# Kernel tuning notes

Hardware: AMD Instinct MI355X
Metric: run time of the kernel (lower is better)

## Reference

```python
import math
import jax, jax.numpy as jnp
from jax import lax


D_MODEL = 2048
BATCH = 2
SEQ = 8192
DEPTH = 4

D_MIX = D_MODEL
S5_WIDTH = D_MIX // 4
S5_GROUP = 16
S5_GROUPS = S5_WIDTH // S5_GROUP
S5_STATE = 64
S5_DT_MIN = 1e-3
S5_DT_MAX = 1e-1
S5_EIG_CLIP = -1e-4
GDN_HEAD_DIM = 128
GDN_WIDTH = D_MIX // 2
GDN_HEADS = GDN_WIDTH // GDN_HEAD_DIM
GDN_CHUNK = 64
LRU_WIDTH = D_MIX - S5_WIDTH - GDN_WIDTH
LRU_BLOCKS = 8
LRU_BLOCK = LRU_WIDTH // LRU_BLOCKS
LRU_C = 8.0
CONV_WIDTH = 4
D_FF = ((8 * D_MODEL // 3 + 255) // 256) * 256
IN_SPLITS = (S5_WIDTH, 3 * GDN_WIDTH, GDN_WIDTH, GDN_HEADS, GDN_HEADS, LRU_WIDTH, LRU_WIDTH)
D_IN_PROJ = sum(IN_SPLITS)
LN_EPS = 1e-5
RMS_EPS = 1e-6
DEEPNORM_ALPHA = (2.0 * DEPTH) ** 0.25
DEEPNORM_BETA = (8.0 * DEPTH) ** -0.25
MACARON_WEIGHT = 0.5


def layer_norm(x, g, b):
    xf = x.astype(jnp.float32)
    mu = jnp.mean(xf, axis=-1, keepdims=True)
    xc = xf - mu
    var = jnp.mean(xc * xc, axis=-1, keepdims=True)
    return (xc * lax.rsqrt(var + LN_EPS) * g + b).astype(x.dtype)


def swiglu(x, w_gate, w_up, w_down):
    return (jax.nn.silu(x @ w_gate) * (x @ w_up)) @ w_down


def causal_depthwise_conv(x, w):
    k_width, seq = w.shape[0], x.shape[1]
    xp = jnp.pad(x, ((0, 0), (k_width - 1, 0), (0, 0)))
    y = xp[:, 0:seq] * w[0]
    for k in range(1, k_width):
        y = y + xp[:, k:k + seq] * w[k]
    return y


def linear_recurrence_combine(left, right):
    a_l, b_l = left
    a_r, b_r = right
    return a_l * a_r, a_r * b_l + b_r


def s5_mixer(u, lam_re, lam_im, b_re, b_im, c_re, c_im, d, log_step, w_glu, b_glu):
    bsz, seq, _ = u.shape
    uf = u.astype(jnp.float32).reshape(bsz, seq, S5_GROUPS, S5_GROUP)
    lam = lax.complex(jnp.minimum(lam_re.astype(jnp.float32), S5_EIG_CLIP), lam_im.astype(jnp.float32))
    dt = jnp.exp(log_step.astype(jnp.float32))[:, None]
    lam_bar = jnp.exp(lam * dt)
    b_mat = lax.complex(b_re.astype(jnp.float32), b_im.astype(jnp.float32))
    b_bar = ((lam_bar - 1.0) / lam)[..., None] * b_mat
    bu = jnp.einsum('blgp,gnp->blgn', uf.astype(jnp.complex64), b_bar)
    a = jnp.broadcast_to(lam_bar, bu.shape)
    _, h = lax.associative_scan(linear_recurrence_combine, (a, bu), axis=1)
    c_mat = lax.complex(c_re.astype(jnp.float32), c_im.astype(jnp.float32))
    y = jnp.einsum('blgn,gpn->blgp', h, c_mat).real + d.astype(jnp.float32).reshape(S5_GROUPS, S5_GROUP) * uf
    y = jax.nn.gelu(y.reshape(bsz, seq, S5_WIDTH))
    return y * jax.nn.sigmoid(y @ w_glu + b_glu)


def l2_normalize(x):
    return x * lax.rsqrt(jnp.sum(x * x, axis=-1, keepdims=True) + RMS_EPS)


def chunk_gated_delta_rule(q, k, v, g, beta):
    bsz, seq, heads, dk = q.shape
    dv = v.shape[-1]
    n_chunks = seq // GDN_CHUNK

    def to_chunks(t):
        return t.reshape(bsz, n_chunks, GDN_CHUNK, heads, -1).transpose(1, 0, 3, 2, 4)

    q, k, v = to_chunks(q), to_chunks(k), to_chunks(v)
    beta_c = beta.reshape(bsz, n_chunks, GDN_CHUNK, heads).transpose(1, 0, 3, 2)
    gc = jnp.cumsum(g.reshape(bsz, n_chunks, GDN_CHUNK, heads).transpose(1, 0, 3, 2), axis=-1)
    causal = jnp.tril(jnp.ones((GDN_CHUNK, GDN_CHUNK), dtype=bool))
    strict = jnp.tril(jnp.ones((GDN_CHUNK, GDN_CHUNK), dtype=bool), -1)
    decay = jnp.exp(jnp.where(causal, gc[..., :, None] - gc[..., None, :], -jnp.inf))
    k_beta = k * beta_c[..., None]
    v_beta = v * beta_c[..., None]
    m = jnp.where(strict, jnp.einsum('nbhid,nbhjd->nbhij', k_beta, k) * decay, 0.0)
    t_mat = jnp.eye(GDN_CHUNK, dtype=jnp.float32) + m
    rhs = jnp.concatenate([v_beta, k_beta * jnp.exp(gc)[..., None]], axis=-1)
    sol = lax.linalg.triangular_solve(t_mat, rhs, left_side=True, lower=True, unit_diagonal=True)
    u_val, w_val = sol[..., :dv], sol[..., dv:]
    qk = jnp.where(causal, jnp.einsum('nbhid,nbhjd->nbhij', q, k) * decay, 0.0)
    q_dec = q * jnp.exp(gc)[..., None]
    k_dec = k * jnp.exp(gc[..., -1:] - gc)[..., None]
    g_last = jnp.exp(gc[..., -1])

    def step(state, xs):
        u_i, w_i, qd_i, qk_i, kd_i, gl_i = xs
        v_new = u_i - jnp.einsum('bhck,bhkv->bhcv', w_i, state)
        o_i = jnp.einsum('bhck,bhkv->bhcv', qd_i, state) + jnp.einsum('bhij,bhjv->bhiv', qk_i, v_new)
        state = state * gl_i[..., None, None] + jnp.einsum('bhck,bhcv->bhkv', kd_i, v_new)
        return state, o_i

    state0 = jnp.zeros((bsz, heads, dk, dv), jnp.float32)
    _, o = lax.scan(step, state0, (u_val, w_val, q_dec, qk, k_dec, g_last))
    return o.transpose(1, 0, 3, 2, 4).reshape(bsz, seq, heads, dv)


def gdn_mixer(qkv, z, a_logit, b_logit, conv_w, a_log, dt_bias, norm_g):
    bsz, seq, _ = qkv.shape
    qkv = jax.nn.silu(causal_depthwise_conv(qkv, conv_w)).astype(jnp.float32)
    q, k, v = jnp.split(qkv, 3, axis=-1)
    heads_shape = (bsz, seq, GDN_HEADS, GDN_HEAD_DIM)
    q = l2_normalize(q.reshape(heads_shape)) * (GDN_HEAD_DIM ** -0.5)
    k = l2_normalize(k.reshape(heads_shape))
    v = v.reshape(heads_shape)
    beta = jax.nn.sigmoid(b_logit.astype(jnp.float32))
    g = -jnp.exp(a_log.astype(jnp.float32)) * jax.nn.softplus(a_logit.astype(jnp.float32) + dt_bias)
    o = chunk_gated_delta_rule(q, k, v, g, beta)
    o = o * lax.rsqrt(jnp.mean(o * o, axis=-1, keepdims=True) + RMS_EPS) * norm_g
    o = o * jax.nn.silu(z.astype(jnp.float32).reshape(heads_shape))
    return o.reshape(bsz, seq, GDN_WIDTH)


def rglru_mixer(xb, gate, conv_w, conv_b, w_a, b_a, w_x, b_x, lam):
    bsz, seq, _ = xb.shape
    xc = (causal_depthwise_conv(xb, conv_w) + conv_b).astype(jnp.float32)
    xh = xc.reshape(bsz, seq, LRU_BLOCKS, LRU_BLOCK)
    r = jax.nn.sigmoid(jnp.einsum('blhi,hij->blhj', xh, w_a).reshape(bsz, seq, LRU_WIDTH) + b_a)
    i = jax.nn.sigmoid(jnp.einsum('blhi,hij->blhj', xh, w_x).reshape(bsz, seq, LRU_WIDTH) + b_x)
    log_a = -LRU_C * r * jax.nn.softplus(-lam.astype(jnp.float32))
    a = jnp.exp(log_a)
    bt = jnp.sqrt(-jnp.expm1(2.0 * log_a)) * (i * xc)
    _, h = lax.associative_scan(linear_recurrence_combine, (a, bt), axis=1)
    return h * jax.nn.gelu(gate.astype(jnp.float32))


def setup_inputs(seed: int = 0) -> dict:
    key = jax.random.key(seed)
    keys = jax.random.split(key, 64)
    counter = [0]

    def nk():
        counter[0] += 1
        return keys[counter[0]]

    def normal(shape, scale):
        return jax.random.normal(nk(), shape, jnp.float32) * scale

    def uniform(shape, lo, hi):
        return jax.random.uniform(nk(), shape, jnp.float32, lo, hi)

    L = DEPTH
    inp = {}
    inp['x'] = normal((BATCH, SEQ, D_MODEL), 1.0)
    inp['ffn1_w_gate'] = normal((L, D_MODEL, D_FF), D_MODEL ** -0.5)
    inp['ffn1_w_up'] = normal((L, D_MODEL, D_FF), D_MODEL ** -0.5)
    inp['ffn1_w_down'] = normal((L, D_FF, D_MODEL), DEEPNORM_BETA * D_FF ** -0.5)
    inp['ln1_g'] = 1.0 + normal((L, D_MODEL), 0.02)
    inp['ln1_b'] = normal((L, D_MODEL), 0.02)
    inp['w_in'] = normal((L, D_MODEL, D_IN_PROJ), D_MODEL ** -0.5)
    n_idx = jnp.arange(S5_STATE, dtype=jnp.float32)
    inp['s5_lambda_re'] = -0.5 + normal((L, S5_GROUPS, S5_STATE), 0.01)
    inp['s5_lambda_im'] = math.pi * n_idx + normal((L, S5_GROUPS, S5_STATE), 0.01)
    inp['s5_b_re'] = normal((L, S5_GROUPS, S5_STATE, S5_GROUP), (2.0 * S5_GROUP) ** -0.5)
    inp['s5_b_im'] = normal((L, S5_GROUPS, S5_STATE, S5_GROUP), (2.0 * S5_GROUP) ** -0.5)
    inp['s5_c_re'] = normal((L, S5_GROUPS, S5_GROUP, S5_STATE), S5_STATE ** -0.5)
    inp['s5_c_im'] = normal((L, S5_GROUPS, S5_GROUP, S5_STATE), S5_STATE ** -0.5)
    inp['s5_d'] = normal((L, S5_WIDTH), 1.0)
    inp['s5_log_step'] = uniform((L, S5_GROUPS), math.log(S5_DT_MIN), math.log(S5_DT_MAX))
    inp['s5_w_glu'] = normal((L, S5_WIDTH, S5_WIDTH), S5_WIDTH ** -0.5)
    inp['s5_b_glu'] = normal((L, S5_WIDTH), 0.02)
    inp['gdn_conv_w'] = normal((L, CONV_WIDTH, 3 * GDN_WIDTH), CONV_WIDTH ** -0.5)
    inp['gdn_a_log'] = jnp.log(uniform((L, GDN_HEADS), 1.0, 16.0))
    dt = jnp.exp(uniform((L, GDN_HEADS), math.log(1e-3), math.log(1e-1)))
    inp['gdn_dt_bias'] = dt + jnp.log(-jnp.expm1(-dt))
    inp['gdn_norm_g'] = 1.0 + normal((L, GDN_HEAD_DIM), 0.02)
    inp['lru_conv_w'] = normal((L, CONV_WIDTH, LRU_WIDTH), CONV_WIDTH ** -0.5)
    inp['lru_conv_b'] = normal((L, LRU_WIDTH), 0.02)
    inp['lru_w_a'] = normal((L, LRU_BLOCKS, LRU_BLOCK, LRU_BLOCK), LRU_BLOCK ** -0.5)
    inp['lru_b_a'] = normal((L, LRU_WIDTH), 0.02)
    inp['lru_w_x'] = normal((L, LRU_BLOCKS, LRU_BLOCK, LRU_BLOCK), LRU_BLOCK ** -0.5)
    inp['lru_b_x'] = normal((L, LRU_WIDTH), 0.02)
    a0 = uniform((L, LRU_WIDTH), 0.9, 0.999) ** (1.0 / LRU_C)
    inp['lru_lambda'] = jnp.log(a0) - jnp.log1p(-a0)
    inp['w_out'] = normal((L, D_MIX, D_MODEL), DEEPNORM_BETA * D_MIX ** -0.5)
    inp['ln2_g'] = 1.0 + normal((L, D_MODEL), 0.02)
    inp['ln2_b'] = normal((L, D_MODEL), 0.02)
    inp['ffn2_w_gate'] = normal((L, D_MODEL, D_FF), D_MODEL ** -0.5)
    inp['ffn2_w_up'] = normal((L, D_MODEL, D_FF), D_MODEL ** -0.5)
    inp['ffn2_w_down'] = normal((L, D_FF, D_MODEL), DEEPNORM_BETA * D_FF ** -0.5)
    inp['ln3_g'] = 1.0 + normal((L, D_MODEL), 0.02)
    inp['ln3_b'] = normal((L, D_MODEL), 0.02)
    return inp


def reference(x, ffn1_w_gate, ffn1_w_up, ffn1_w_down, ln1_g, ln1_b, w_in,
              s5_lambda_re, s5_lambda_im, s5_b_re, s5_b_im, s5_c_re, s5_c_im, s5_d, s5_log_step,
              s5_w_glu, s5_b_glu, gdn_conv_w, gdn_a_log, gdn_dt_bias, gdn_norm_g,
              lru_conv_w, lru_conv_b, lru_w_a, lru_b_a, lru_w_x, lru_b_x, lru_lambda,
              w_out, ln2_g, ln2_b, ffn2_w_gate, ffn2_w_up, ffn2_w_down, ln3_g, ln3_b):
    split_points = []
    acc = 0
    for size in IN_SPLITS[:-1]:
        acc += size
        split_points.append(acc)
    for l in range(DEPTH):
        x = layer_norm(DEEPNORM_ALPHA * x + MACARON_WEIGHT * swiglu(x, ffn1_w_gate[l], ffn1_w_up[l], ffn1_w_down[l]),
                       ln1_g[l], ln1_b[l])
        proj = x @ w_in[l]
        s5_u, gdn_qkv, gdn_z, gdn_a, gdn_b, lru_x, lru_gate = jnp.split(proj, split_points, axis=-1)
        y_s5 = s5_mixer(s5_u, s5_lambda_re[l], s5_lambda_im[l], s5_b_re[l], s5_b_im[l], s5_c_re[l], s5_c_im[l],
                        s5_d[l], s5_log_step[l], s5_w_glu[l], s5_b_glu[l])
        y_gdn = gdn_mixer(gdn_qkv, gdn_z, gdn_a, gdn_b, gdn_conv_w[l], gdn_a_log[l], gdn_dt_bias[l], gdn_norm_g[l])
        y_lru = rglru_mixer(lru_x, lru_gate, lru_conv_w[l], lru_conv_b[l], lru_w_a[l], lru_b_a[l],
                            lru_w_x[l], lru_b_x[l], lru_lambda[l])
        mixed = jnp.concatenate([y_s5, y_gdn, y_lru], axis=-1) @ w_out[l]
        x = layer_norm(DEEPNORM_ALPHA * x + mixed.astype(x.dtype), ln2_g[l], ln2_b[l])
        x = layer_norm(DEEPNORM_ALPHA * x + MACARON_WEIGHT * swiglu(x, ffn2_w_gate[l], ffn2_w_up[l], ffn2_w_down[l]),
                       ln3_g[l], ln3_b[l])
    return x
```

## Files before the change

### kernel.hip

```cpp
#include <hip/hip_runtime.h>
#include <cstdio>
#include <cstdint>

#define LAS __attribute__((address_space(3)))
#define GAS __attribute__((address_space(1)))
typedef unsigned short bf16_t;
typedef short bf16x8 __attribute__((ext_vector_type(8)));
typedef float f32x4 __attribute__((ext_vector_type(4)));
typedef float f32x2 __attribute__((ext_vector_type(2)));
typedef unsigned u32x4 __attribute__((ext_vector_type(4)));
typedef unsigned u32x2 __attribute__((ext_vector_type(2)));

constexpr int D_MODEL = 2048, BATCH = 2, SEQ = 8192, DEPTH = 4, M_TOK = BATCH * SEQ;
constexpr int D_FF = 5632, S5_W = 512, S5_G = 32, S5_P = 16, S5_N = 64;
constexpr int GDN_W = 1024, GDN_H = 8, GDN_D = 128, CH = 64, NCH = SEQ / CH  , NCHT = BATCH * NCH  ;
constexpr int LRU_W = 512;
constexpr int D_IN = 5648;
constexpr int N_IN_PAD = 5888;
constexpr float LN_EPS = 1e-5f, RMS_EPS = 1e-6f;
constexpr float DN_ALPHA = 1.6817928305074290f;

__device__ __forceinline__ unsigned cvt_pk_bf16(float lo, float hi) { unsigned r; asm volatile("v_cvt_pk_bf16_f32 %0, %1, %2" : "=v"(r) : "v"(lo), "v"(hi)); return r; }
__device__ __forceinline__ unsigned f2bf(float f) { unsigned u = __builtin_bit_cast(unsigned, f); return (u + 0x7fffu + ((u >> 16) & 1u)) >> 16; }
__device__ __forceinline__ float bf2f(unsigned h) { return __builtin_bit_cast(float, h << 16); }
__device__ __forceinline__ float bflo(unsigned w) { return __builtin_bit_cast(float, w << 16); }
__device__ __forceinline__ float bfhi(unsigned w) { return __builtin_bit_cast(float, w & 0xffff0000u); }
__device__ __forceinline__ float rcpf_(float x) { return __builtin_amdgcn_rcpf(x); }
__device__ __forceinline__ float rsqf_(float x) { return __builtin_amdgcn_rsqf(x); }
__device__ __forceinline__ float sqrtf_(float x) { return __builtin_amdgcn_sqrtf(x); }
__device__ __forceinline__ float sigmoidf_(float x) { return rcpf_(1.0f + __expf(-x)); }
__device__ __forceinline__ float siluf_(float x) { return x * rcpf_(1.0f + __expf(-x)); }
__device__ __forceinline__ float gelu_tanh(float x) { const float u = 0.7978845608028654f * (x + 0.044715f * x * x * x); return x * rcpf_(1.0f + __expf(-2.0f * u)); }
__device__ __forceinline__ float log1p_small(float e) { return e < 0.01f ? e * (1.0f - e * (0.5f - e * (1.0f / 3.0f))) : __logf(1.0f + e); }
__device__ __forceinline__ float softplusf_(float x) { return fmaxf(x, 0.f) + log1p_small(__expf(-fabsf(x))); }
__device__ __forceinline__ float expm1_neg(float z) {
    return fabsf(z) < 0.1f ? z * (1.0f + z * (0.5f + z * ((1.0f / 6.0f) + z * ((1.0f / 24.0f) + z * (1.0f / 120.0f))))) : __expf(z) - 1.0f; }
__device__ __forceinline__ float wave_sum(float v) {
#pragma unroll
    for (int o = 1; o < 64; o <<= 1) v += __shfl_xor(v, o);
    return v;
}

namespace pg8 {
constexpr int BM = 256, BK = 64, HALF = 128, HTB = HALF * BK * 2, STAGE_BYTES = 8 * HTB, NXCD = 8, WGM = 8;
__host__ __device__ __forceinline__ int lds_byte(int r, int c) { const int st = (r >> 4) * 2 + (c >> 5), rr = r & 15, cc = c & 31, ob = rr * 64 + cc * 2; return st * 1024 + (ob ^ (((ob >> 9) & 1) << 5)); }
__host__ __device__ __forceinline__ void stage_rc(int b, int& R, int& C) { const int st = b / 1024, sb = b % 1024, swz = sb ^ (((sb >> 9) & 1) << 5); R = (st >> 1) * 16 + swz / 64; C = (st & 1) * 32 + (swz % 64) / 2; }
__host__ __device__ __forceinline__ int perm32(int rho) { const int n = rho >> 4, i = rho & 15; return 8 * (i >> 2) + 4 * n + (i & 3); }

struct Unit { int pm, pn; };

struct GeoStd {
    const char* A; const char* B; int lda, ldb, K;
    __device__ __forceinline__ int nt() const { return K / BK; }
    __device__ __forceinline__ int a_voff(int R, int C) const { return (R * lda + C) * 2; }
    __device__ __forceinline__ int b_voff(int R, int C) const { return (R * ldb + C) * 2; }
    __device__ __forceinline__ long a_hstep() const { return (long)HALF * lda * 2; }
    __device__ __forceinline__ long b_hstep() const { return (long)HALF * ldb * 2; }
    __device__ __forceinline__ const char* a_base(const Unit& u) const { return A + (size_t)u.pm * BM * lda * 2; }
    __device__ __forceinline__ const char* b_base(const Unit& u) const { return B + (size_t)u.pn * BM * ldb * 2; }
};

struct StaticOrder {
    int nM, nN, nwg, G, c;
    __device__ void init(int M, int N, int G_, int c_) { nM = M / BM; nN = N / BM; nwg = nM * nN; G = G_; c = c_; }
    __device__ bool next(int i, Unit& u) const {
        if (c < 0) return false;
        const long L = (long)i * G + c; if (L >= nwg) return false;
        int wgid = (int)L; { const int q = nwg / NXCD, r = nwg % NXCD, xcd = wgid % NXCD, off = wgid / NXCD; wgid = (xcd < r ? xcd * (q + 1) : r * (q + 1) + (xcd - r) * q) + off; }
        const int nig = WGM * nN, gid = wgid / nig, fm = gid * WGM, gsz = (nM - fm) < WGM ? (nM - fm) : WGM;
        u.pm = fm + ((wgid % nig) % gsz); u.pn = (wgid % nig) / gsz; return true;
    }
};
struct GroupOrder {
    int nunits, per, G, c;
    __device__ bool next(int i, Unit& u) const { if (c < 0) return false; const long L = (long)i * G + c; if (L >= nunits) return false; u.pm = (int)L / per; u.pn = (int)L % per; return true; }
};

template <class Geo, class Epi, class Sched, bool ALIGN_EPI>
__device__ __forceinline__ void gemm_phase(LAS unsigned char* lds, int wave_id, const Geo& g, const Sched& S, const Epi& E) {
    int tid = threadIdx.x; asm volatile("" : "+v"(tid));
    const int wid = __builtin_amdgcn_readfirstlane(tid >> 6), lane = tid & 63, wr = wid >> 2, wc = wid & 3, fr = lane & 15, fq = lane >> 4;
    const int nt = g.nt();
    int voffA[2], voffB[2];
#pragma unroll
    for (int i = 0; i < 2; ++i) { int R, C; stage_rc(tid * 16 + i * 8192, R, C); const int Rb = Epi::PERM ? ((R & ~31) + perm32(R & 31)) : R;
        voffA[i] = g.a_voff(R, C); voffB[i] = g.b_voff(Rb, C); }
    const long kstep = (long)(BK * 2);
    const long hstepA = g.a_hstep(), hstepB = g.b_hstep();
    const unsigned ldsw = (unsigned)wid * 1024u;
    const int aoff = lds_byte(wr * 64 + fr, fq * 8), boff = lds_byte(wc * 32 + fr, fq * 8);
#define PG8_SA(b, h) (((b) * 2 + (h)) * HTB)
#define PG8_SB(b, h) ((4 + (b) * 2 + (h)) * HTB)
#define PG8_STAGE(bufoff, gbase, voff) do { _Pragma("unroll") for (int _i = 0; _i < 2; ++_i) \
        __builtin_amdgcn_global_load_lds((const unsigned*)((const char*)(gbase) + (voff)[_i]), (LAS unsigned*)(lds + (bufoff) + ldsw + _i * 8192), 16, 0, 0); } while (0)
#define PG8_LDA(dst, b, h) do { _Pragma("unroll") for (int m = 0; m < 4; ++m) _Pragma("unroll") for (int k = 0; k < 2; ++k) dst[m][k] = *(const LAS bf16x8*)(lds + PG8_SA(b, h) + aoff + m * 2048 + k * 1024); } while (0)
#define PG8_LDB(dst, b, h) do { _Pragma("unroll") for (int n = 0; n < 2; ++n) _Pragma("unroll") for (int k = 0; k < 2; ++k) dst[n][k] = *(const LAS bf16x8*)(lds + PG8_SB(b, h) + boff + n * 2048 + k * 1024); } while (0)
#define PG8_MMA(ai, bj, At, Bt) do { __builtin_amdgcn_s_setprio(1); _Pragma("unroll") for (int m = 0; m < 4; ++m) _Pragma("unroll") for (int n = 0; n < 2; ++n) _Pragma("unroll") for (int k = 0; k < 2; ++k) \
        acc[ai][bj][m][n] = __builtin_amdgcn_mfma_f32_16x16x32_bf16(Bt[n][k], At[m][k], acc[ai][bj][m][n], 0, 0, 0); __builtin_amdgcn_s_setprio(0); } while (0)
#define PG8_WAIT_V(n) asm volatile("s_waitcnt vmcnt(" #n ")" ::: "memory")
#define PG8_WAIT_L(n) asm volatile("s_waitcnt lgkmcnt(" #n ")" ::: "memory")
#define PG8_BAR __builtin_amdgcn_s_barrier()
#define PG8_SCHED __builtin_amdgcn_sched_barrier(0)
    Unit cur, nxt; int ui = 0;
    if (!S.next(0, cur)) return;
    f32x4 acc[2][2][4][2];
#pragma unroll
    for (int a = 0; a < 2; ++a)
#pragma unroll
        for (int b = 0; b < 2; ++b)
#pragma unroll
            for (int m = 0; m < 4; ++m)
#pragma unroll
                for (int n = 0; n < 2; ++n) acc[a][b][m][n] = (f32x4){0.f, 0.f, 0.f, 0.f};
    bf16x8 At[4][2], B0[2][2], B1[2][2];
    const char* cA = g.a_base(cur); const char* cB = g.b_base(cur);
    PG8_STAGE(PG8_SB(0, 0), cB, voffB); PG8_STAGE(PG8_SB(0, 1), cB + hstepB, voffB); PG8_STAGE(PG8_SA(0, 0), cA, voffA); PG8_STAGE(PG8_SA(0, 1), cA + hstepA, voffA);
    if (wr == 1) PG8_BAR;
    PG8_WAIT_V(2); PG8_BAR;
    PG8_STAGE(PG8_SB(1, 0), cB + kstep, voffB); PG8_STAGE(PG8_SA(1, 0), cA + kstep, voffA); PG8_STAGE(PG8_SB(1, 1), cB + hstepB + kstep, voffB);
    PG8_WAIT_V(6); PG8_BAR;
    for (;;) {
        const bool has_next = S.next(ui + 1, nxt);
        const char* nA = has_next ? g.a_base(nxt) : cA; const char* nB = has_next ? g.b_base(nxt) : cB;
        for (int t = 0; t < nt; t += 2) {
            const bool last = (t == nt - 2);
            const char* a1 = cA + (long)(t + 1) * kstep;
            const char* a2 = last ? nA : cA + (long)(t + 2) * kstep; const char* b2 = last ? nB : cB + (long)(t + 2) * kstep;
            const char* a3 = a2 + kstep; const char* b3 = b2 + kstep;
            PG8_LDB(B0, 0, 0); PG8_LDB(B1, 0, 1); PG8_SCHED; PG8_LDA(At, 0, 0); PG8_STAGE(PG8_SA(1, 1), a1 + hstepA, voffA);
            PG8_WAIT_V(8); PG8_WAIT_L(0); PG8_BAR; PG8_MMA(0, 0, At, B0); PG8_MMA(0, 1, At, B1); PG8_BAR; PG8_SCHED;
            PG8_LDA(At, 0, 1); PG8_STAGE(PG8_SB(0, 0), b2, voffB); PG8_STAGE(PG8_SB(0, 1), b2 + hstepB, voffB); PG8_STAGE(PG8_SA(0, 0), a2, voffA);
            PG8_WAIT_V(8); PG8_WAIT_L(0); PG8_BAR; PG8_MMA(1, 0, At, B0); PG8_MMA(1, 1, At, B1); PG8_BAR; PG8_SCHED;
            PG8_LDB(B0, 1, 0); PG8_LDB(B1, 1, 1); PG8_SCHED; PG8_LDA(At, 1, 0); PG8_STAGE(PG8_SA(0, 1), a2 + hstepA, voffA);
            PG8_WAIT_V(8); PG8_WAIT_L(0); PG8_BAR; PG8_MMA(0, 0, At, B0); PG8_MMA(0, 1, At, B1); PG8_BAR; PG8_SCHED;
            PG8_LDA(At, 1, 1); PG8_STAGE(PG8_SB(1, 0), b3, voffB); PG8_STAGE(PG8_SB(1, 1), b3 + hstepB, voffB); PG8_STAGE(PG8_SA(1, 0), a3, voffA);
            PG8_WAIT_V(8); PG8_WAIT_L(0); PG8_BAR; PG8_MMA(1, 0, At, B0); PG8_MMA(1, 1, At, B1); PG8_BAR; PG8_SCHED;
        }
        if constexpr (ALIGN_EPI) { if (wr == 0) PG8_BAR; }
        {
            Unit ue = cur; int fr_e = fr, fq_e = fq; asm volatile("" : "+s"(ue.pm), "+s"(ue.pn), "+v"(fr_e), "+v"(fq_e));
            E(acc, ue, wr, wc, fr_e, fq_e); }
        if (!has_next) break;
#pragma unroll
        for (int a = 0; a < 2; ++a)
#pragma unroll
            for (int b = 0; b < 2; ++b)
#pragma unroll
                for (int m = 0; m < 4; ++m)
#pragma unroll
                    for (int n = 0; n < 2; ++n) acc[a][b][m][n] = (f32x4){0.f, 0.f, 0.f, 0.f};
        cur = nxt; cA = nA; cB = nB; ++ui;
        if constexpr (ALIGN_EPI) { if (wr == 1) PG8_BAR; }
    }
    PG8_WAIT_V(0);
    if constexpr (!ALIGN_EPI) { if (wr == 0) PG8_BAR; }
    PG8_BAR;
#undef PG8_SA
#undef PG8_SB
#undef PG8_STAGE
#undef PG8_LDA
#undef PG8_LDB
#undef PG8_MMA
#undef PG8_WAIT_V
#undef PG8_WAIT_L
#undef PG8_BAR
#undef PG8_SCHED
}
}

using pg8::Unit;
struct EpiSwiGLU {
    static constexpr bool PERM = true;
    bf16_t* H;
    __device__ __forceinline__ void operator()(const f32x4 (&acc)[2][2][4][2], const Unit& u, int wr, int wc, int fr, int fq) const {
        const int row0 = u.pm * 256 + wr * 64 + fr, col0 = u.pn * 128 + wc * 32 + 8 * fq;
#pragma unroll
        for (int ai = 0; ai < 2; ++ai)
#pragma unroll
            for (int m = 0; m < 4; ++m) {
                bf16_t* rowp = H + (size_t)(row0 + ai * 128 + m * 16) * D_FF + col0;
                const f32x4 g0 = acc[ai][0][m][0], g1 = acc[ai][0][m][1], u0 = acc[ai][1][m][0], u1 = acc[ai][1][m][1];
                u32x4 w;
                w.x = cvt_pk_bf16(siluf_(g0[0]) * u0[0], siluf_(g0[1]) * u0[1]); w.y = cvt_pk_bf16(siluf_(g0[2]) * u0[2], siluf_(g0[3]) * u0[3]);
                w.z = cvt_pk_bf16(siluf_(g1[0]) * u1[0], siluf_(g1[1]) * u1[1]); w.w = cvt_pk_bf16(siluf_(g1[2]) * u1[2], siluf_(g1[3]) * u1[3]);
                *(u32x4*)rowp = w;
            }
    }
};
struct EpiResid {
    static constexpr bool PERM = false;
    const float* res; float* out; float scale;
    __device__ __forceinline__ void operator()(const f32x4 (&acc)[2][2][4][2], const Unit& u, int wr, int wc, int fr, int fq) const {
        const int row0 = u.pm * 256 + wr * 64 + fr, col0 = u.pn * 256 + wc * 32 + 4 * fq;
#pragma unroll
        for (int ai = 0; ai < 2; ++ai)
#pragma unroll
            for (int m = 0; m < 4; ++m) {
                const size_t off = (size_t)(row0 + ai * 128 + m * 16) * D_MODEL + col0;
#pragma unroll
                for (int bj = 0; bj < 2; ++bj)
#pragma unroll
                    for (int n = 0; n < 2; ++n) { const f32x4 r = *(const f32x4*)(res + off + bj * 128 + n * 16); *(f32x4*)(out + off + bj * 128 + n * 16) = r * DN_ALPHA + acc[ai][bj][m][n] * scale; }
            }
    }
};
struct EpiInproj {
    static constexpr bool PERM = true;
    bf16_t *U5, *QKV, *Z, *LX, *LG; float* AB;
    __device__ __forceinline__ void operator()(const f32x4 (&acc)[2][2][4][2], const Unit& u, int wr, int wc, int fr, int fq) const {
        const int row0 = u.pm * 256 + wr * 64 + fr;
        const int pn = u.pn;
#pragma unroll
        for (int ai = 0; ai < 2; ++ai)
#pragma unroll
            for (int m = 0; m < 4; ++m) {
                const int row = row0 + ai * 128 + m * 16;
#pragma unroll
                for (int bj = 0; bj < 2; ++bj) {
                    const int c = pn * 256 + bj * 128 + wc * 32 + 8 * fq;
                    const f32x4 v0 = acc[ai][bj][m][0], v1 = acc[ai][bj][m][1];
                    if (pn == 22) {
                        if (bj == 0 && wc == 0 && fq < 2) { float* p = AB + (size_t)row * 16 + 8 * fq; *(f32x4*)p = v0; *(f32x4*)(p + 4) = v1; }
                    } else {
                        u32x4 w; w.x = cvt_pk_bf16(v0[0], v0[1]); w.y = cvt_pk_bf16(v0[2], v0[3]); w.z = cvt_pk_bf16(v1[0], v1[1]); w.w = cvt_pk_bf16(v1[2], v1[3]);
                        bf16_t* p;
                        if (pn < 2) { const int g = c >> 4, hf = c & 8; p = U5 + ((size_t)g * M_TOK + row) * 16 + hf; }
                        else if (pn < 14) p = QKV + (size_t)row * 3072 + (c - 512);
                        else if (pn < 18) p = Z + (size_t)row * 1024 + (c - 3584);
                        else if (pn < 20) p = LX + (size_t)row * 512 + (c - 4608);
                        else p = LG + (size_t)row * 512 + (c - 5120);
                        *(u32x4*)p = w;
                    }
                }
            }
    }
};
struct EpiS5S {
    static constexpr bool PERM = false;
    float* S;
    __device__ __forceinline__ void operator()(const f32x4 (&acc)[2][2][4][2], const Unit& u, int wr, int wc, int fr, int fq) const {
        const int g = u.pm, row0 = wr * 64 + fr, col0 = wc * 32 + 4 * fq;
#pragma unroll
        for (int ai = 0; ai < 2; ++ai)
#pragma unroll
            for (int m = 0; m < 4; ++m) { float* p = S + ((size_t)g * NCHT + row0 + ai * 128 + m * 16) * 128 + col0;
#pragma unroll
                for (int n = 0; n < 2; ++n) *(f32x4*)(p + n * 16) = acc[ai][0][m][n]; }
    }
};
struct EpiS5Intra {
    static constexpr bool PERM = false;
    float* Y;
    __device__ __forceinline__ void operator()(const f32x4 (&acc)[2][2][4][2], const Unit& u, int wr, int wc, int fr, int fq) const {
        const int g = u.pm, j = u.pn, row0 = wr * 64 + fr;
#pragma unroll
        for (int ai = 0; ai < 2; ++ai)
#pragma unroll
            for (int m = 0; m < 4; ++m) { const int bc = row0 + ai * 128 + m * 16;
#pragma unroll
                for (int bj = 0; bj < 2; ++bj)
#pragma unroll
                    for (int n = 0; n < 2; ++n) { const int col = j * 256 + bj * 128 + wc * 32 + 16 * n + 4 * fq, t = col >> 4, p = col & 15;
                        *(f32x4*)(Y + ((size_t)bc * CH + t) * S5_W + g * 16 + p) = acc[ai][bj][m][n]; }
            }
    }
};
struct EpiS5Inter {
    static constexpr bool PERM = false;
    const float* Y; const bf16_t* U5; const float* dvec; bf16_t* YACT;
    __device__ __forceinline__ void operator()(const f32x4 (&acc)[2][2][4][2], const Unit& u, int wr, int wc, int fr, int fq) const {
        const int g = u.pm, j = u.pn, row0 = wr * 64 + fr;
#pragma unroll
        for (int ai = 0; ai < 2; ++ai)
#pragma unroll
            for (int m = 0; m < 4; ++m) { const int bc = row0 + ai * 128 + m * 16;
#pragma unroll
                for (int bj = 0; bj < 2; ++bj)
#pragma unroll
                    for (int n = 0; n < 2; ++n) { const int col = j * 256 + bj * 128 + wc * 32 + 16 * n + 4 * fq, t = col >> 4, p = col & 15;
                        const size_t tok = (size_t)bc * CH + t; const int ch = g * 16 + p;
                        const f32x4 y0 = *(const f32x4*)(Y + tok * S5_W + ch);
                        const u32x2 uu = *(const u32x2*)(U5 + ((size_t)g * M_TOK + tok) * 16 + p);
                        const f32x4 d0 = *(const f32x4*)(dvec + ch);
                        const f32x4 a0 = acc[ai][bj][m][n];
                        const float o0 = gelu_tanh(a0[0] + y0[0] + d0[0] * bflo(uu.x)), o1 = gelu_tanh(a0[1] + y0[1] + d0[1] * bfhi(uu.x));
                        const float o2 = gelu_tanh(a0[2] + y0[2] + d0[2] * bflo(uu.y)), o3 = gelu_tanh(a0[3] + y0[3] + d0[3] * bfhi(uu.y));
                        u32x2 w; w.x = cvt_pk_bf16(o0, o1); w.y = cvt_pk_bf16(o2, o3);
                        *(u32x2*)(YACT + tok * S5_W + ch) = w; }
                asm volatile("" ::: "memory");
            }
    }
};
struct EpiGLU {
    static constexpr bool PERM = true;
    const bf16_t* YACT; const float* bglu; bf16_t* CAT;
    __device__ __forceinline__ void operator()(const f32x4 (&acc)[2][2][4][2], const Unit& u, int wr, int wc, int fr, int fq) const {
        const int row0 = u.pm * 256 + wr * 64 + fr;
#pragma unroll
        for (int ai = 0; ai < 2; ++ai)
#pragma unroll
            for (int m = 0; m < 4; ++m) { const size_t row = (size_t)(row0 + ai * 128 + m * 16);
#pragma unroll
                for (int bj = 0; bj < 2; ++bj) { const int col = u.pn * 256 + bj * 128 + wc * 32 + 8 * fq;
                    const u32x4 yy = *(const u32x4*)(YACT + row * S5_W + col);
                    const f32x4 b0 = *(const f32x4*)(bglu + col), b1 = *(const f32x4*)(bglu + col + 4);
                    const f32x4 a0 = acc[ai][bj][m][0] + b0, a1 = acc[ai][bj][m][1] + b1;
                    u32x4 w;
                    w.x = cvt_pk_bf16(bflo(yy.x) * sigmoidf_(a0[0]), bfhi(yy.x) * sigmoidf_(a0[1])); w.y = cvt_pk_bf16(bflo(yy.y) * sigmoidf_(a0[2]), bfhi(yy.y) * sigmoidf_(a0[3]));
                    w.z = cvt_pk_bf16(bflo(yy.z) * sigmoidf_(a1[0]), bfhi(yy.z) * sigmoidf_(a1[1])); w.w = cvt_pk_bf16(bflo(yy.w) * sigmoidf_(a1[2]), bfhi(yy.w) * sigmoidf_(a1[3]));
                    *(u32x4*)(CAT + row * D_MODEL + col) = w; }
            }
    }
};
struct EpiLRU {
    static constexpr bool PERM = true;
    const bf16_t* XC; const float *ba, *bx, *lam; float *LA, *LB;
    __device__ __forceinline__ void operator()(const f32x4 (&acc)[2][2][4][2], const Unit& u, int wr, int wc, int fr, int fq) const {
        const int row0 = u.pm * 256 + wr * 64 + fr, ch = u.pn * 128 + wc * 32 + 8 * fq;
        float sp[8], bav[8], bxv[8];
#pragma unroll
        for (int e = 0; e < 8; ++e) { sp[e] = -8.0f * softplusf_(-lam[ch + e]); bav[e] = ba[ch + e]; bxv[e] = bx[ch + e]; }
#pragma unroll
        for (int ai = 0; ai < 2; ++ai)
#pragma unroll
            for (int m = 0; m < 4; ++m) { const size_t row = (size_t)(row0 + ai * 128 + m * 16);
                const u32x4 xx = *(const u32x4*)(XC + row * LRU_W + ch);
                float xc[8] = {bflo(xx.x), bfhi(xx.x), bflo(xx.y), bfhi(xx.y), bflo(xx.z), bfhi(xx.z), bflo(xx.w), bfhi(xx.w)};
                float av[8], bv[8];
#pragma unroll
                for (int e = 0; e < 8; ++e) { const float ra = acc[ai][0][m][e >> 2][e & 3] + bav[e], rx = acc[ai][1][m][e >> 2][e & 3] + bxv[e];
                    const float r = sigmoidf_(ra), ig = sigmoidf_(rx), la = sp[e] * r; av[e] = __expf(la); bv[e] = sqrtf_(fmaxf(-expm1_neg(2.0f * la), 0.f)) * (ig * xc[e]); }
                *(f32x4*)(LA + row * LRU_W + ch) = (f32x4){av[0], av[1], av[2], av[3]}; *(f32x4*)(LA + row * LRU_W + ch + 4) = (f32x4){av[4], av[5], av[6], av[7]};
                *(f32x4*)(LB + row * LRU_W + ch) = (f32x4){bv[0], bv[1], bv[2], bv[3]}; *(f32x4*)(LB + row * LRU_W + ch + 4) = (f32x4){bv[4], bv[5], bv[6], bv[7]};
            }
    }
};

#define XB_TMO      128
#define XB_XCNT(j)  (256  + 64 * (j))
#define XB_XSUB(j)  (1280 + 64 * (j))
#define XB_XGEN(j)  (2304 + 64 * (j))
#define XB_TOP      3328
#define XB_TOPGEN   3392
#define XCD_BAR_WORDS 3456
#define XB_SPIN_CAP (1u << 22)
__device__ __forceinline__ unsigned xb_ld(unsigned* p)              { return __hip_atomic_load(p, __ATOMIC_RELAXED, __HIP_MEMORY_SCOPE_AGENT); }
__device__ __forceinline__ unsigned xb_add(unsigned* p, unsigned v) { return __hip_atomic_fetch_add(p, v, __ATOMIC_RELAXED, __HIP_MEMORY_SCOPE_AGENT); }
__device__ __forceinline__ unsigned xb_xcc_id() { return (unsigned)__builtin_amdgcn_s_getreg((3 << 11) | 20) & 0xFu; }
#define XB_SPIN(cond, bar) do { unsigned _sp = 0; while (cond) { __builtin_amdgcn_s_sleep(1); \
    if ((++_sp & 255u) == 0u) { if (xb_ld(&(bar)[XB_TMO])) break; if (_sp > XB_SPIN_CAP) { atomicAdd(&(bar)[XB_TMO], 1u); break; } } } } while (0)
struct XcdBarrier { unsigned* bar; unsigned x; volatile LAS unsigned* st; };
__device__ __forceinline__ XcdBarrier xcd_barrier_post(unsigned* bar, volatile LAS unsigned* st) {
    XcdBarrier b; b.bar = bar; b.x = xb_xcc_id(); b.st = st;
    if (threadIdx.x == 0) (void)xb_add(&bar[XB_XCNT(b.x)], 1u);
    return b;
}
__device__ __forceinline__ void xcd_barrier_complete(unsigned* bar, unsigned x, unsigned& nloc, unsigned& nx) {
    const unsigned G = gridDim.x * gridDim.y * gridDim.z;
    unsigned sum, cnt, mine, sp = 0u;
    for (;;) {
        sum = 0u; cnt = 0u; mine = 0u;
#pragma unroll
        for (unsigned j = 0; j < 16; ++j) { const unsigned c = xb_ld(&bar[XB_XCNT(j)]); sum += c; cnt += (c > 0u) ? 1u : 0u; mine = (j == x) ? c : mine; }
        if (sum == G) break;
        __builtin_amdgcn_s_sleep(1);
        if ((++sp & 255u) == 0u) { if (xb_ld(&bar[XB_TMO])) break; if (sp > XB_SPIN_CAP) { atomicAdd(&bar[XB_TMO], 1u); break; } }
    }
    nloc = mine > 0u ? mine : 1u; nx = cnt > 0u ? cnt : 1u;
}
__device__ __forceinline__ void xcd_barrier(const XcdBarrier& b) {
    asm volatile("s_waitcnt vmcnt(0)" ::: "memory");
    __syncthreads();
    if (threadIdx.x == 0) {
        unsigned* bar = b.bar; unsigned bx = b.x;
        __builtin_amdgcn_s_waitcnt(0);
        unsigned nloc = b.st[0], nx = b.st[1];
        if (nloc == 0u) { xcd_barrier_complete(bar, bx, nloc, nx); b.st[0] = nloc; b.st[1] = nx; }
        const unsigned old = xb_add(&bar[XB_XSUB(bx)], 1u);
        const unsigned gen = old / nloc;
        if (old + 1u == (gen + 1u) * nloc) {
            __builtin_amdgcn_fence(__ATOMIC_RELEASE, "agent");
            asm volatile("s_waitcnt vmcnt(0)" ::: "memory");
            const unsigned og = xb_add(&bar[XB_TOP], 1u);
            const unsigned tg = og / nx;
            if (og + 1u == (tg + 1u) * nx) xb_add(&bar[XB_TOPGEN], 1u);
            else XB_SPIN(xb_ld(&bar[XB_TOPGEN]) == tg, bar);
            __builtin_amdgcn_fence(__ATOMIC_ACQUIRE, "agent");
            xb_add(&bar[XB_XGEN(bx)], 1u);
            asm volatile("s_waitcnt vmcnt(0)" ::: "memory");
        } else {
            XB_SPIN(xb_ld(&bar[XB_XGEN(bx)]) == gen, bar);
            __builtin_amdgcn_fence(__ATOMIC_ACQUIRE, "agent");
            asm volatile("s_waitcnt vmcnt(0)" ::: "memory");
        }
    }
    __syncthreads();
}

constexpr size_t al256(size_t x) { return (x + 255) & ~(size_t)255; }
constexpr size_t WS_CTL = 0, CTL_BYTES = 1u << 20;
constexpr size_t SZ_WGU = (size_t)2 * D_FF * D_MODEL * 2, SZ_WD = (size_t)D_MODEL * D_FF * 2, SZ_WIN = (size_t)N_IN_PAD * D_MODEL * 2, SZ_WOUT = (size_t)D_MODEL * D_MODEL * 2;
constexpr size_t WS_WGU1 = WS_CTL + CTL_BYTES, WS_WGU2 = WS_WGU1 + SZ_WGU, WS_WD1 = WS_WGU2 + SZ_WGU, WS_WD2 = WS_WD1 + SZ_WD, WS_WIN = WS_WD2 + SZ_WD, WS_WOUT = WS_WIN + SZ_WIN;
constexpr size_t WS_WGLU = WS_WOUT + SZ_WOUT, WS_WLRU = WS_WGLU + (size_t)512 * 512 * 2;
constexpr size_t WS_KTAB = WS_WLRU + (size_t)1024 * 512 * 2;
constexpr size_t WS_PTAB = WS_KTAB + (size_t)32 * 16 * 128 * 16 * 2;
constexpr size_t WS_QTAB = WS_PTAB + (size_t)32 * 256 * 1024 * 2;
constexpr size_t WS_XN = WS_QTAB + (size_t)32 * 1024 * 256 * 2;
constexpr size_t WS_H = WS_XN + (size_t)M_TOK * D_MODEL * 2;
constexpr size_t WS_U5 = WS_H + (size_t)M_TOK * D_FF * 2;
constexpr size_t WS_QKV = WS_U5 + (size_t)M_TOK * 512 * 2;
constexpr size_t WS_Z = WS_QKV + (size_t)M_TOK * 3072 * 2;
constexpr size_t WS_AB = WS_Z + (size_t)M_TOK * 1024 * 2;
constexpr size_t WS_LX = WS_AB + (size_t)M_TOK * 16 * 4;
constexpr size_t WS_LG = WS_LX + (size_t)M_TOK * 512 * 2;
constexpr size_t WS_XC = WS_LG + (size_t)M_TOK * 512 * 2;
constexpr int NUNIT = BATCH * GDN_H * NCH;
constexpr size_t WS_GU = WS_XC + (size_t)M_TOK * 512 * 2;
constexpr size_t WS_GW = WS_GU + (size_t)NUNIT * 64 * 128 * 4;
constexpr size_t WS_GQD = WS_GW + (size_t)NUNIT * 16384;
constexpr size_t WS_GKD = WS_GQD + (size_t)NUNIT * 16384;
constexpr size_t WS_GQK = WS_GKD + (size_t)NUNIT * 16384;
constexpr size_t WS_GL = WS_GQK + (size_t)NUNIT * 8192;
constexpr size_t WS_GO = WS_GL + al256((size_t)NUNIT * 4);
constexpr size_t WS_S5S = WS_GO + (size_t)M_TOK * 1024 * 4;
constexpr size_t WS_HEXT = WS_S5S + (size_t)32 * 256 * 128 * 4;
constexpr size_t WS_YIN = WS_HEXT + (size_t)32 * 256 * 256 * 2;
constexpr size_t WS_YACT = WS_YIN + (size_t)M_TOK * 512 * 4;
constexpr size_t WS_LA = WS_YACT + (size_t)M_TOK * 512 * 2;
constexpr size_t WS_LB = WS_LA + (size_t)M_TOK * 512 * 4;
constexpr size_t WS_CA = WS_LB + (size_t)M_TOK * 512 * 4;
constexpr size_t WS_CB = WS_CA + (size_t)NCHT * 512 * 4;
constexpr size_t WS_CIN = WS_CB + (size_t)NCHT * 512 * 4;
constexpr size_t WS_CAT = WS_CIN + (size_t)NCHT * 512 * 4;
constexpr size_t WS_END = WS_CAT + (size_t)M_TOK * D_MODEL * 2;
constexpr int CW_BAR = 4096;

constexpr int RING_BYTES = 131072, LDSCTL_OFF = RING_BYTES, MISC_OFF = LDSCTL_OFF + 320, LDS_BYTES = 147456;
constexpr int NWAVES = 8;

struct Params { const float* in[36]; float* out; unsigned char* ws; };
typedef const __attribute__((address_space(4))) unsigned char* kptr_t;
__device__ __forceinline__ kptr_t karg_base() { kptr_t k = (kptr_t)__builtin_amdgcn_kernarg_segment_ptr(); asm volatile("" : "+s"(k)); return k; }
__device__ __forceinline__ const float* KIN(int i) { return *(const float* const __attribute__((address_space(4)))*)(karg_base() + 8 * i); }
__device__ __forceinline__ float* KOUT() { return *(float* const __attribute__((address_space(4)))*)(karg_base() + 8 * 36); }
__device__ __forceinline__ unsigned char* KWS() { return *(unsigned char* const __attribute__((address_space(4)))*)(karg_base() + 8 * 37); }
struct Frame {
    LAS unsigned char* lds; int tid, lane, wave, G, bid;
    __device__ __forceinline__ int gw() const { return bid * NWAVES + wave; }
    __device__ __forceinline__ int ngw() const { return G * NWAVES; }
    __device__ __forceinline__ int gt() const { return bid * (NWAVES * 64) + tid; }
    __device__ __forceinline__ int ngt() const { return G * NWAVES * 64; }
};
#define LDS_WAIT() asm volatile("s_waitcnt lgkmcnt(0)" ::: "memory")
__device__ __forceinline__ Frame fresh(const Frame& F0) { Frame F = F0; int w = F0.wave; asm volatile("" : "+s"(w)); int ln = (int)__builtin_amdgcn_mbcnt_hi(~0u, __builtin_amdgcn_mbcnt_lo(~0u, 0u)); asm volatile("" : "+v"(ln));
    F.wave = w; F.lane = ln; F.tid = w * 64 + ln;
    int b = blockIdx.x, g = gridDim.x; asm volatile("" : "+s"(b), "+s"(g)); F.bid = b; F.G = g; return F; }

struct MapId { __device__ __forceinline__ int operator()(int n) const { return n; } };
struct MapGU { int half; __device__ __forceinline__ int operator()(int n) const { return 256 * (n >> 7) + 128 * half + (n & 127); } };
struct MapIn { __device__ __forceinline__ int operator()(int n) const { return n < 4608 ? n : (n < 4624 ? 5632 + (n - 4608) : n - 16); } };
template <int K, int N, class Map>
__device__ __forceinline__ void transpose_item(const float* W, bf16_t* WT, LAS float* scr, int item, int lane, const Map map) {
    const int nblk = (N + 31) >> 5, kb = item / nblk, nb = item - kb * nblk, k0 = 64 * kb, n0 = 32 * nb;
    const int nn = n0 + (lane & 31); const bool nok = nn < N;
#pragma unroll 8
    for (int i = 0; i < 32; ++i) { const int kk = 2 * i + (lane >> 5); scr[kk * 33 + (lane & 31)] = nok ? W[(size_t)(k0 + kk) * N + nn] : 0.f; }
    LDS_WAIT(); asm volatile("" ::: "memory");
    const int c = lane & 7;
#pragma unroll
    for (int j = 0; j < 4; ++j) { const int n = (lane >> 3) + 8 * j; const LAS float* s = scr + (8 * c) * 33 + n;
        u32x4 o; o.x = cvt_pk_bf16(s[0 * 33], s[1 * 33]); o.y = cvt_pk_bf16(s[2 * 33], s[3 * 33]); o.z = cvt_pk_bf16(s[4 * 33], s[5 * 33]); o.w = cvt_pk_bf16(s[6 * 33], s[7 * 33]);
        if (n0 + n < N) *(u32x4*)(WT + (size_t)map(n0 + n) * K + k0 + 8 * c) = o; }
    LDS_WAIT(); asm volatile("" ::: "memory");
}
__device__ __forceinline__ void cplx_pow(float lre, float lim, float dt, int d, float& zr, float& zi) {
    const float mag = __expf((float)d * lre * dt);
    const double rev = (double)d * ((double)dt * (double)lim) * 0.15915494309189535;
    const float r = (float)(rev - rint(rev));
    zr = mag * __builtin_amdgcn_cosf(r); zi = mag * __builtin_amdgcn_sinf(r);
}
__device__ __forceinline__ void s5_coef(float lre, float lim, float dt, float& cr, float& ci) {
    const float a = lre * dt; const double rev = ((double)dt * (double)lim) * 0.15915494309189535; const float r = (float)(rev - rint(rev));
    const float cb = __builtin_amdgcn_cosf(r), sb = __builtin_amdgcn_sinf(r), sh = __builtin_amdgcn_sinf(0.5f * r);
    const float er = expm1_neg(a) * cb - 2.0f * sh * sh, ei = __expf(a) * sb;
    const float den = rcpf_(lre * lre + lim * lim);
    cr = (er * lre + ei * lim) * den; ci = (ei * lre - er * lim) * den;
}
__device__ __forceinline__ void phase_convert(const Frame& F, int l) {
    unsigned char* ws = KWS();
    LAS float* scr = (LAS float*)(F.lds + F.wave * 8448);
    const int gw = F.gw(), NGW = F.ngw();
    constexpr int I_GU = (D_MODEL / 64) * (D_FF / 32), I_DN = (D_FF / 64) * (D_MODEL / 32), I_IN = (D_MODEL / 64) * ((D_IN + 31) / 32), I_OUT = (D_MODEL / 64) * (D_MODEL / 32), I_GLU = (512 / 64) * (512 / 32);
    constexpr int NITEMS = 4 * I_GU + 2 * I_DN + I_IN + I_OUT + I_GLU;
    const size_t oGU = (size_t)l * D_MODEL * D_FF, oIN = (size_t)l * D_MODEL * D_IN, oOUT = (size_t)l * D_MODEL * D_MODEL, oGLU = (size_t)l * 512 * 512;
    for (int it = gw; it < NITEMS; it += NGW) {
        int r = it;
        if (r < I_GU) { transpose_item<D_MODEL, D_FF>(KIN(1) + oGU, (bf16_t*)(ws + WS_WGU1), scr, r, F.lane, MapGU{0}); continue; } r -= I_GU;
        if (r < I_GU) { transpose_item<D_MODEL, D_FF>(KIN(2) + oGU, (bf16_t*)(ws + WS_WGU1), scr, r, F.lane, MapGU{1}); continue; } r -= I_GU;
        if (r < I_DN) { transpose_item<D_FF, D_MODEL>(KIN(3) + oGU, (bf16_t*)(ws + WS_WD1), scr, r, F.lane, MapId{}); continue; } r -= I_DN;
        if (r < I_GU) { transpose_item<D_MODEL, D_FF>(KIN(31) + oGU, (bf16_t*)(ws + WS_WGU2), scr, r, F.lane, MapGU{0}); continue; } r -= I_GU;
        if (r < I_GU) { transpose_item<D_MODEL, D_FF>(KIN(32) + oGU, (bf16_t*)(ws + WS_WGU2), scr, r, F.lane, MapGU{1}); continue; } r -= I_GU;
        if (r < I_DN) { transpose_item<D_FF, D_MODEL>(KIN(33) + oGU, (bf16_t*)(ws + WS_WD2), scr, r, F.lane, MapId{}); continue; } r -= I_DN;
        if (r < I_IN) { transpose_item<D_MODEL, D_IN>(KIN(6) + oIN, (bf16_t*)(ws + WS_WIN), scr, r, F.lane, MapIn{}); continue; } r -= I_IN;
        if (r < I_OUT) { transpose_item<D_MODEL, D_MODEL>(KIN(28) + oOUT, (bf16_t*)(ws + WS_WOUT), scr, r, F.lane, MapId{}); continue; } r -= I_OUT;
        transpose_item<512, 512>(KIN(15) + oGLU, (bf16_t*)(ws + WS_WGLU), scr, r, F.lane, MapId{});
    }
    const int gt = F.gt(), NGT = F.ngt();
    { const float* wa = KIN(23) + (size_t)l * 8 * 64 * 64; const float* wx = KIN(25) + (size_t)l * 8 * 64 * 64; bf16_t* WL = (bf16_t*)(ws + WS_WLRU);
      for (int idx = gt; idx < 1024 * 512; idx += NGT) { const int row = idx >> 9, k = idx & 511, pn = row >> 8, bj = (row >> 7) & 1, j = row & 127, c = 128 * pn + j, h = c >> 6;
          float v = 0.f; if ((k >> 6) == h) v = (bj ? wx : wa)[(h * 64 + (k & 63)) * 64 + (c & 63)];
          WL[idx] = (bf16_t)f2bf(v); } }
    const float* lre_ = KIN(7) + l * 2048; const float* lim_ = KIN(8) + l * 2048; const float* bre = KIN(9) + (size_t)l * 32768; const float* bim = KIN(10) + (size_t)l * 32768;
    const float* cre = KIN(11) + (size_t)l * 32768; const float* cim = KIN(12) + (size_t)l * 32768; const float* lstep = KIN(14) + l * 32;
    { bf16_t* KT = (bf16_t*)(ws + WS_KTAB);
      for (int idx = gt; idx < 32 * 16 * 128 * 16; idx += NGT) { const int g = idx >> 15, p = (idx >> 11) & 15, e = (idx >> 4) & 127, q = idx & 15;
          float acc = 0.f;
          if (e < 64) { const int d = 63 - e; const float dt = __expf(lstep[g]);
              for (int n = 0; n < 64; ++n) { const float lre = fminf(lre_[g * 64 + n], -1e-4f), lim = lim_[g * 64 + n];
                  float zr, zi, cr, ci; cplx_pow(lre, lim, dt, d, zr, zi); s5_coef(lre, lim, dt, cr, ci);
                  const float br = bre[(g * 64 + n) * 16 + q], bi = bim[(g * 64 + n) * 16 + q];
                  const float bbr = cr * br - ci * bi, bbi = cr * bi + ci * br;
                  const float wr_ = zr * bbr - zi * bbi, wi_ = zr * bbi + zi * bbr;
                  const float c_r = cre[(g * 16 + p) * 64 + n], c_i = cim[(g * 16 + p) * 64 + n];
                  acc += c_r * wr_ - c_i * wi_; } }
          KT[idx] = (bf16_t)f2bf(acc); } }
    { bf16_t* PT = (bf16_t*)(ws + WS_PTAB);
      for (int idx = gt; idx < 32 * 128 * 1024; idx += NGT) { const int g = idx >> 17, r = (idx >> 10) & 127, k = idx & 1023, n = r >> 1, ri = r & 1, s = k >> 4, q = k & 15;
          const float dt = __expf(lstep[g]); const float lre = fminf(lre_[g * 64 + n], -1e-4f), lim = lim_[g * 64 + n];
          float zr, zi, cr, ci; cplx_pow(lre, lim, dt, 63 - s, zr, zi); s5_coef(lre, lim, dt, cr, ci);
          const float br = bre[(g * 64 + n) * 16 + q], bi = bim[(g * 64 + n) * 16 + q];
          const float bbr = cr * br - ci * bi, bbi = cr * bi + ci * br;
          const float v = ri ? (zr * bbi + zi * bbr) : (zr * bbr - zi * bbi);
          PT[((size_t)g * 256 + r) * 1024 + k] = (bf16_t)f2bf(v); } }
    { bf16_t* QT = (bf16_t*)(ws + WS_QTAB);
      for (int idx = gt; idx < 32 * 1024 * 256; idx += NGT) { const int g = idx >> 18, row = (idx >> 8) & 1023, r = idx & 255, t = row >> 4, p = row & 15;
          float v = 0.f;
          if (r < 128) { const int n = r >> 1, ri = r & 1; const float dt = __expf(lstep[g]); const float lre = fminf(lre_[g * 64 + n], -1e-4f), lim = lim_[g * 64 + n];
              float zr, zi; cplx_pow(lre, lim, dt, t + 1, zr, zi);
              const float c_r = cre[(g * 16 + p) * 64 + n], c_i = cim[(g * 16 + p) * 64 + n];
              v = ri ? -(c_r * zi + c_i * zr) : (c_r * zr - c_i * zi); }
          QT[idx] = (bf16_t)f2bf(v); } }
}
__device__ __forceinline__ void phase_x_to_bf16(const Frame& F, const float* x, bf16_t* XN) {
    const size_t n8 = (size_t)M_TOK * D_MODEL / 8;
    for (size_t i = F.gt(); i < n8; i += F.ngt()) { const f32x4 a = *(const f32x4*)(x + i * 8), b = *(const f32x4*)(x + i * 8 + 4);
        u32x4 w; w.x = cvt_pk_bf16(a[0], a[1]); w.y = cvt_pk_bf16(a[2], a[3]); w.z = cvt_pk_bf16(b[0], b[1]); w.w = cvt_pk_bf16(b[2], b[3]); *(u32x4*)(XN + i * 8) = w; }
}
__device__ __forceinline__ void phase_ln(const Frame& F, float* X, const float* gam, const float* bet, bf16_t* XN) {
    f32x4 gv[8], bv[8];
#pragma unroll
    for (int j = 0; j < 8; ++j) { gv[j] = *(const f32x4*)(gam + 4 * F.lane + 256 * j); bv[j] = *(const f32x4*)(bet + 4 * F.lane + 256 * j); }
    for (int m = F.gw(); m < M_TOK; m += F.ngw()) {
        float* xr = X + (size_t)m * D_MODEL + 4 * F.lane; f32x4 v[8]; float s = 0.f;
#pragma unroll
        for (int j = 0; j < 8; ++j) { v[j] = *(const f32x4*)(xr + 256 * j); s += (v[j][0] + v[j][1]) + (v[j][2] + v[j][3]); }
        const float mean = wave_sum(s) * (1.f / D_MODEL); float s2 = 0.f;
#pragma unroll
        for (int j = 0; j < 8; ++j) { v[j] = v[j] - mean; s2 += (v[j][0] * v[j][0] + v[j][1] * v[j][1]) + (v[j][2] * v[j][2] + v[j][3] * v[j][3]); }
        const float rstd = rsqf_(wave_sum(s2) * (1.f / D_MODEL) + LN_EPS);
        bf16_t* xo = XN + (size_t)m * D_MODEL + 4 * F.lane;
#pragma unroll
        for (int j = 0; j < 8; ++j) { const f32x4 o = v[j] * rstd * gv[j] + bv[j]; *(f32x4*)(xr + 256 * j) = o;
            u32x2 w; w.x = cvt_pk_bf16(o[0], o[1]); w.y = cvt_pk_bf16(o[2], o[3]); *(u32x2*)(xo + 256 * j) = w; }
    }
}

__device__ __forceinline__ void phase_lru_conv(const Frame& F, const bf16_t* LX, const float* cw, const float* cb, bf16_t* XC) {
    const int nitems = M_TOK * 64;
    for (int it = F.gt(); it < nitems; it += F.ngt()) {
        const int row = it >> 6, c8 = (it & 63) * 8, t = row & (SEQ - 1);
        float acc[8];
#pragma unroll
        for (int e = 0; e < 8; ++e) acc[e] = cb[c8 + e];
#pragma unroll
        for (int k = 0; k < 4; ++k) { const int dt_ = 3 - k; if (t - dt_ >= 0) {
                const u32x4 xx = *(const u32x4*)(LX + (size_t)(row - dt_) * LRU_W + c8);
                const f32x4 w0 = *(const f32x4*)(cw + k * LRU_W + c8), w1 = *(const f32x4*)(cw + k * LRU_W + c8 + 4);
                acc[0] += w0[0] * bflo(xx.x); acc[1] += w0[1] * bfhi(xx.x); acc[2] += w0[2] * bflo(xx.y); acc[3] += w0[3] * bfhi(xx.y);
                acc[4] += w1[0] * bflo(xx.z); acc[5] += w1[1] * bfhi(xx.z); acc[6] += w1[2] * bflo(xx.w); acc[7] += w1[3] * bfhi(xx.w); } }
        u32x4 w; w.x = cvt_pk_bf16(acc[0], acc[1]); w.y = cvt_pk_bf16(acc[2], acc[3]); w.z = cvt_pk_bf16(acc[4], acc[5]); w.w = cvt_pk_bf16(acc[6], acc[7]);
        *(u32x4*)(XC + (size_t)row * LRU_W + c8) = w;
    }
}
__device__ __forceinline__ void phase_lru_p1(const Frame& F, const float* LA, const float* LB, float* CA, float* CB) {
    for (int it = F.gt(); it < NCHT * LRU_W; it += F.ngt()) {
        const int bc = it >> 9, ch = it & 511; const size_t base = (size_t)bc * CH * LRU_W + ch;
        float A = 1.f, B = 0.f;
#pragma unroll 8
        for (int t = 0; t < CH; ++t) { const float a = LA[base + (size_t)t * LRU_W], b = LB[base + (size_t)t * LRU_W]; B = a * B + b; A *= a; }
        CA[it] = A; CB[it] = B;
    }
}
__device__ __forceinline__ void phase_lru_p2(const Frame& F, const float* CA, const float* CB, float* CIN) {
    const int it = F.gt();
    if (it < BATCH * LRU_W) { const int b = it >> 9, ch = it & 511; float h = 0.f;
        for (int c0 = 0; c0 < NCH; c0 += 16) { float av[16], bv[16];
#pragma unroll
            for (int k = 0; k < 16; ++k) { const int o = (b * NCH + c0 + k) * LRU_W + ch; av[k] = CA[o]; bv[k] = CB[o]; }
#pragma unroll
            for (int k = 0; k < 16; ++k) { const int o = (b * NCH + c0 + k) * LRU_W + ch; CIN[o] = h; h = av[k] * h + bv[k]; } } }
}
__device__ __forceinline__ void phase_lru_p3(const Frame& F, const float* LA, const float* LB, const float* CIN, const bf16_t* LG, bf16_t* CAT) {
    for (int it = F.gt(); it < NCHT * LRU_W; it += F.ngt()) {
        const int bc = it >> 9, ch = it & 511; const size_t row0 = (size_t)bc * CH;
        float h = CIN[it];
#pragma unroll 8
        for (int t = 0; t < CH; ++t) { const size_t row = row0 + t; h = LA[row * LRU_W + ch] * h + LB[row * LRU_W + ch];
            const float gt_ = bf2f(LG[row * LRU_W + ch]); CAT[row * D_MODEL + 1536 + ch] = (bf16_t)f2bf(h * gelu_tanh(gt_)); }
    }
}

__device__ __forceinline__ void phase_s5_carry(int tix, const float* lre_, const float* lim_, const float* lstep, const float* S5S, bf16_t* HEXT) {
    if (tix < 0 || tix >= BATCH * 32 * 64) return;
    const int b = tix >> 11, g = (tix >> 6) & 31, n = tix & 63;
    const float dt = __expf(lstep[g]); const float lre = fminf(lre_[g * 64 + n], -1e-4f), lim = lim_[g * 64 + n];
    float ar, ai; cplx_pow(lre, lim, dt, 64, ar, ai);
    float hr = 0.f, hi = 0.f;
    for (int c0 = 0; c0 < NCH; c0 += 16) {
        f32x2 sv[16];
#pragma unroll
        for (int k = 0; k < 16; ++k) sv[k] = *(const f32x2*)(S5S + ((size_t)g * NCHT + b * NCH + c0 + k) * 128 + 2 * n);
#pragma unroll
        for (int k = 0; k < 16; ++k) { const size_t rowi = (size_t)g * NCHT + b * NCH + c0 + k;
            *(unsigned*)(HEXT + rowi * 256 + 2 * n) = cvt_pk_bf16(hr, hi); *(unsigned*)(HEXT + rowi * 256 + 128 + 2 * n) = 0u;
            const float nr = ar * hr - ai * hi + sv[k][0], ni = ar * hi + ai * hr + sv[k][1]; hr = nr; hi = ni; } }
}

__device__ __forceinline__ int fragoff(int m, int k, int KS) { const int idx = k & 31, g = (idx & 15) >> 2, j = (idx & 3) + 4 * (idx >> 4); return ((((m >> 4) * KS + (k >> 5)) * 64) + 16 * g + (m & 15)) * 8 + j; }
__device__ __forceinline__ bf16x8 ldsfrag(LAS unsigned char* lds, int base, int stride, int row0, int k0, int lane) { return *(const LAS bf16x8*)(lds + base + (row0 + (lane & 15)) * stride + (k0 + 8 * (lane >> 4)) * 2); }
constexpr int GP_QS = 0, GP_KS = 18432, GP_VT = 36864, GP_KBT = 57344, GP_ST = 77824, GP_TB = 110592, GP_MISC = 120832, GP_TMP = GP_MISC + 1024;
__device__ __forceinline__ void gdn_prep_unit(const Frame& F, int l, int unit) {
    unsigned char* ws = KWS(); LAS unsigned char* lds = F.lds;
    const int tid = F.tid, lane = F.lane, wave = F.wave;
    const int c = unit & (NCH - 1), bh = unit >> 7, h = bh & 7, b = bh >> 3, t0 = c * CH; const size_t tok0 = (size_t)b * SEQ + t0;
    const bf16_t* QKV = (const bf16_t*)(ws + WS_QKV); const float* AB = (const float*)(ws + WS_AB);
    LAS float* gcs = (LAS float*)(lds + GP_MISC); LAS float* betas = gcs + 64; LAS float* egs = gcs + 128; LAS float* egls = gcs + 192;
    LAS float* Mf = (LAS float*)(lds + GP_ST); LAS float* Xf = (LAS float*)(lds + GP_KS); LAS float* Tmp = (LAS float*)(lds + GP_TMP);
    if (wave == 0) {
        const float al = AB[(tok0 + lane) * 16 + h], bl = AB[(tok0 + lane) * 16 + 8 + h];
        float g = -__expf(KIN(18)[l * 8 + h]) * softplusf_(al + KIN(19)[l * 8 + h]);
#pragma unroll
        for (int o = 1; o < 64; o <<= 1) { const float t = __shfl_up(g, o); if (lane >= o) g += t; }
        const float glast = __shfl(g, 63);
        gcs[lane] = g; betas[lane] = sigmoidf_(bl); egs[lane] = __expf(g); egls[lane] = __expf(glast - g);
        if (lane == 0) ((float*)(ws + WS_GL))[unit] = __expf(glast);
    }
    __syncthreads();
    {
        const float* convw = KIN(17) + (size_t)l * 4 * 3072;
        float cw[3][4][2];
#pragma unroll
        for (int sg = 0; sg < 3; ++sg)
#pragma unroll
            for (int k = 0; k < 4; ++k) { const f32x2 w = *(const f32x2*)(convw + k * 3072 + sg * 1024 + h * 128 + 2 * lane); cw[sg][k][0] = w[0]; cw[sg][k][1] = w[1]; }
        float xw[3][3][2];
        const int i0 = wave * 8;
#pragma unroll
        for (int j = 0; j < 3; ++j) { const int tt = t0 + i0 - 3 + j;
#pragma unroll
            for (int sg = 0; sg < 3; ++sg) { unsigned v = 0u; if (tt >= 0) v = *(const unsigned*)(QKV + ((size_t)b * SEQ + tt) * 3072 + sg * 1024 + h * 128 + 2 * lane); xw[sg][j][0] = bflo(v); xw[sg][j][1] = bfhi(v); } }
#pragma unroll
        for (int ii = 0; ii < 8; ++ii) { const int i = i0 + ii; float y[3][2];
#pragma unroll
            for (int sg = 0; sg < 3; ++sg) { const unsigned v = *(const unsigned*)(QKV + (tok0 + i) * 3072 + sg * 1024 + h * 128 + 2 * lane); const float x0 = bflo(v), x1 = bfhi(v);
                y[sg][0] = siluf_(cw[sg][0][0] * xw[sg][0][0] + cw[sg][1][0] * xw[sg][1][0] + cw[sg][2][0] * xw[sg][2][0] + cw[sg][3][0] * x0);
                y[sg][1] = siluf_(cw[sg][0][1] * xw[sg][0][1] + cw[sg][1][1] * xw[sg][1][1] + cw[sg][2][1] * xw[sg][2][1] + cw[sg][3][1] * x1);
                xw[sg][0][0] = xw[sg][1][0]; xw[sg][0][1] = xw[sg][1][1]; xw[sg][1][0] = xw[sg][2][0]; xw[sg][1][1] = xw[sg][2][1]; xw[sg][2][0] = x0; xw[sg][2][1] = x1; }
            const float ssq = wave_sum(y[0][0] * y[0][0] + y[0][1] * y[0][1]), ssk = wave_sum(y[1][0] * y[1][0] + y[1][1] * y[1][1]);
            const float rq = rsqf_(ssq + RMS_EPS) * 0.08838834764831845f, rk = rsqf_(ssk + RMS_EPS);
            const float q0 = y[0][0] * rq, q1 = y[0][1] * rq, k0 = y[1][0] * rk, k1 = y[1][1] * rk;
            const float be = betas[i], eg = egs[i], egl = egls[i];
            *(LAS unsigned*)(lds + GP_QS + i * 288 + lane * 4) = cvt_pk_bf16(q0, q1);
            *(LAS unsigned*)(lds + GP_KS + i * 288 + lane * 4) = cvt_pk_bf16(k0, k1);
            *(LAS bf16_t*)(lds + GP_VT + (2 * lane) * 160 + i * 2) = (bf16_t)f2bf(y[2][0] * be); *(LAS bf16_t*)(lds + GP_VT + (2 * lane + 1) * 160 + i * 2) = (bf16_t)f2bf(y[2][1] * be);
            *(LAS bf16_t*)(lds + GP_KBT + (2 * lane) * 160 + i * 2) = (bf16_t)f2bf(k0 * be * eg); *(LAS bf16_t*)(lds + GP_KBT + (2 * lane + 1) * 160 + i * 2) = (bf16_t)f2bf(k1 * be * eg);
            *(LAS unsigned*)(lds + GP_ST + fragoff(i, 2 * lane, 4) * 2) = cvt_pk_bf16(q0 * eg, q1 * eg);
            *(LAS bf16_t*)(lds + GP_ST + 16384 + fragoff(2 * lane, i, 2) * 2) = (bf16_t)f2bf(k0 * egl);
            *(LAS bf16_t*)(lds + GP_ST + 16384 + fragoff(2 * lane + 1, i, 2) * 2) = (bf16_t)f2bf(k1 * egl);
        }
    }
    __syncthreads();
    {
        u32x4* dq = (u32x4*)(ws + WS_GQD + (size_t)unit * 16384); u32x4* dk = (u32x4*)(ws + WS_GKD + (size_t)unit * 16384);
        const LAS u32x4* sq = (const LAS u32x4*)(lds + GP_ST); const LAS u32x4* sk = (const LAS u32x4*)(lds + GP_ST + 16384);
        dq[tid] = sq[tid]; dq[tid + 512] = sq[tid + 512]; dk[tid] = sk[tid]; dk[tid + 512] = sk[tid + 512];
    }
    __syncthreads();
    {
        const int ti = wave >> 1, tj0 = (wave & 1) * 2;
        f32x4 kk[2], qk[2];
#pragma unroll
        for (int jj = 0; jj < 2; ++jj) { kk[jj] = (f32x4){0.f, 0.f, 0.f, 0.f}; qk[jj] = (f32x4){0.f, 0.f, 0.f, 0.f}; }
#pragma unroll
        for (int s = 0; s < 4; ++s) { const bf16x8 aK = ldsfrag(lds, GP_KS, 288, 16 * ti, 32 * s, lane), aQ = ldsfrag(lds, GP_QS, 288, 16 * ti, 32 * s, lane);
#pragma unroll
            for (int jj = 0; jj < 2; ++jj) { const bf16x8 bK = ldsfrag(lds, GP_KS, 288, 16 * (tj0 + jj), 32 * s, lane);
                kk[jj] = __builtin_amdgcn_mfma_f32_16x16x32_bf16(aK, bK, kk[jj], 0, 0, 0); qk[jj] = __builtin_amdgcn_mfma_f32_16x16x32_bf16(aQ, bK, qk[jj], 0, 0, 0); } }
        LDS_WAIT(); __syncthreads();
#pragma unroll
        for (int jj = 0; jj < 2; ++jj)
#pragma unroll
            for (int r = 0; r < 4; ++r) { const int ii = 16 * ti + 4 * (lane >> 4) + r, jx = 16 * (tj0 + jj) + (lane & 15);
                const float dec = (ii >= jx) ? __expf(gcs[ii] - gcs[jx]) : 0.f;
                Mf[ii * 64 + jx] = (ii > jx) ? betas[ii] * kk[jj][r] * dec : 0.f;
                *(LAS bf16_t*)(lds + GP_ST + 16384 + fragoff(ii, jx, 2) * 2) = (bf16_t)f2bf(qk[jj][r] * dec); }
    }
    __syncthreads();
    {
        for (int e = tid; e < 6 * 256; e += 512) { const int blk = e >> 8, i = (e >> 4) & 15, j = e & 15; const int br = blk < 3 ? 0 : (blk < 5 ? 1 : 2), bc = blk < 3 ? blk + 1 : (blk < 5 ? blk - 1 : 3);
            Xf[(16 * br + i) * 64 + 16 * bc + j] = 0.f; }
        if (wave == 0) { const int bb = lane >> 4, cc = lane & 15; float x[16];
#pragma unroll
            for (int i = 0; i < 16; ++i) { float s = (i == cc) ? 1.f : 0.f;
#pragma unroll
                for (int j = 0; j < i; ++j) s -= Mf[(16 * bb + i) * 64 + 16 * bb + j] * x[j];
                x[i] = s; }
#pragma unroll
            for (int i = 0; i < 16; ++i) Xf[(16 * bb + i) * 64 + 16 * bb + cc] = x[i]; }
    }
    __syncthreads();
    { const int pr = tid >> 8, i = (tid >> 4) & 15, j = tid & 15, lo = 32 * pr, hi = lo + 16; float s = 0.f;
#pragma unroll
      for (int k = 0; k < 16; ++k) s += Mf[(hi + i) * 64 + lo + k] * Xf[(lo + k) * 64 + lo + j];
      Tmp[pr * 256 + i * 16 + j] = s; }
    __syncthreads();
    { const int pr = tid >> 8, i = (tid >> 4) & 15, j = tid & 15, lo = 32 * pr, hi = lo + 16; float s = 0.f;
#pragma unroll
      for (int k = 0; k < 16; ++k) s += Xf[(hi + i) * 64 + hi + k] * Tmp[pr * 256 + k * 16 + j];
      Xf[(hi + i) * 64 + lo + j] = -s; }
    __syncthreads();
#pragma unroll
    for (int rep = 0; rep < 2; ++rep) { const int e = tid + 512 * rep, i = e >> 5, j = e & 31; float s = 0.f;
#pragma unroll 8
        for (int k = 0; k < 32; ++k) s += Mf[(32 + i) * 64 + k] * Xf[k * 64 + j];
        Tmp[i * 32 + j] = s; }
    __syncthreads();
#pragma unroll
    for (int rep = 0; rep < 2; ++rep) { const int e = tid + 512 * rep, i = e >> 5, j = e & 31; float s = 0.f;
#pragma unroll 8
        for (int k = 0; k < 32; ++k) s += Xf[(32 + i) * 64 + 32 + k] * Tmp[k * 32 + j];
        Xf[(32 + i) * 64 + j] = -s; }
    __syncthreads();
    { const int row = tid >> 3, c0 = (tid & 7) * 8; const LAS float* s = Xf + row * 64 + c0;
      u32x4 w; w.x = cvt_pk_bf16(s[0], s[1]); w.y = cvt_pk_bf16(s[2], s[3]); w.z = cvt_pk_bf16(s[4], s[5]); w.w = cvt_pk_bf16(s[6], s[7]);
      *(LAS u32x4*)(lds + GP_TB + row * 160 + c0 * 2) = w; }
    __syncthreads();
    {
        float* GU = (float*)(ws + WS_GU);
#pragma unroll
        for (int i = 0; i < 4; ++i) { f32x4 au = (f32x4){0.f, 0.f, 0.f, 0.f}, aw = (f32x4){0.f, 0.f, 0.f, 0.f};
#pragma unroll
            for (int s = 0; s < 2; ++s) { const bf16x8 a = ldsfrag(lds, GP_TB, 160, 16 * i, 32 * s, lane);
                au = __builtin_amdgcn_mfma_f32_16x16x32_bf16(a, ldsfrag(lds, GP_VT, 160, 16 * wave, 32 * s, lane), au, 0, 0, 0);
                aw = __builtin_amdgcn_mfma_f32_16x16x32_bf16(a, ldsfrag(lds, GP_KBT, 160, 16 * wave, 32 * s, lane), aw, 0, 0, 0); }
            *(f32x4*)(GU + ((((size_t)unit * 8 + wave) * 4 + i) * 64 + lane) * 4) = au;
#pragma unroll
            for (int r = 0; r < 4; ++r) *(LAS bf16_t*)(lds + GP_QS + fragoff(16 * i + 4 * (lane >> 4) + r, 16 * wave + (lane & 15), 4) * 2) = (bf16_t)f2bf(aw[r]); }
    }
    __syncthreads();
    {
        u32x4* dw = (u32x4*)(ws + WS_GW + (size_t)unit * 16384); u32x4* dq = (u32x4*)(ws + WS_GQK + (size_t)unit * 8192);
        const LAS u32x4* sw = (const LAS u32x4*)(lds + GP_QS); const LAS u32x4* sq = (const LAS u32x4*)(lds + GP_ST + 16384);
        dw[tid] = sw[tid]; dw[tid + 512] = sw[tid + 512]; dq[tid] = sq[tid];
    }
    __syncthreads();
}
__device__ __forceinline__ bf16x8 pack2(const f32x4& a, const f32x4& b) { u32x4 w; w.x = cvt_pk_bf16(a[0], a[1]); w.y = cvt_pk_bf16(a[2], a[3]); w.z = cvt_pk_bf16(b[0], b[1]); w.w = cvt_pk_bf16(b[2], b[3]); return __builtin_bit_cast(bf16x8, w); }
constexpr int SC_BUF = 61440, SC_W = 0, SC_QD = 16384, SC_KD = 32768, SC_QK = 49152, SC_U = 57344, SC_OST = 2 * SC_BUF;
__device__ __forceinline__ void gdn_scan_wg(LAS unsigned char* lds, int wave, int lane, int bh, int sl) {
    unsigned char* ws = KWS(); const int b = bh >> 3, h = bh & 7;
    const int role = wave - 1;
    const unsigned char* src0 = ws; size_t ustr0 = 16384; int off0 = 0, n0 = 8;
    if (role == 0 || role == 1) { src0 = ws + WS_GW + (role & 1) * 8192; off0 = SC_W + (role & 1) * 8192; }
    else if (role == 2 || role == 3) { src0 = ws + WS_GQD + (role & 1) * 8192; off0 = SC_QD + (role & 1) * 8192; }
    else if (role == 4 || role == 5) { src0 = ws + WS_GKD + (role & 1) * 8192; off0 = SC_KD + (role & 1) * 8192; }
    else if (role == 6) { src0 = ws + WS_GQK; ustr0 = 8192; off0 = SC_QK; }
    const unsigned char* srcU = ws + WS_GU + (size_t)sl * 4096;
#define SC_LOAD(c_) do { const int unit_ = bh * NCH + (c_); const int bo_ = ((c_) & 1) * SC_BUF; \
        const unsigned char* p_ = src0 + (size_t)unit_ * ustr0 + lane * 16; \
        _Pragma("unroll") for (int k_ = 0; k_ < 8; ++k_) __builtin_amdgcn_global_load_lds((const unsigned*)(p_ + k_ * 1024), (LAS unsigned*)(lds + bo_ + off0 + k_ * 1024), 16, 0, 0); \
        if (role == 6) { const unsigned char* q_ = srcU + (size_t)unit_ * 32768 + lane * 16; \
            _Pragma("unroll") for (int k_ = 0; k_ < 4; ++k_) __builtin_amdgcn_global_load_lds((const unsigned*)(q_ + k_ * 1024), (LAS unsigned*)(lds + bo_ + SC_U + k_ * 1024), 16, 0, 0); } } while (0)
    f32x4 S[8];
#pragma unroll
    for (int j = 0; j < 8; ++j) S[j] = (f32x4){0.f, 0.f, 0.f, 0.f};
    if (wave != 0) { SC_LOAD(0); asm volatile("s_waitcnt vmcnt(0)" ::: "memory"); }
    asm volatile("" ::: "memory"); __builtin_amdgcn_s_barrier(); asm volatile("" ::: "memory");
    float* GO = (float*)(ws + WS_GO);
    for (int c = 0; c < NCH; ++c) {
        if (wave != 0) {
            if (c + 1 < NCH) { SC_LOAD(c + 1); asm volatile("s_waitcnt vmcnt(0)" ::: "memory"); }
        } else {
            const int unit = bh * NCH + c;
            LAS unsigned char* bb = lds + (c & 1) * SC_BUF + lane * 16;
            const float gl = ((const float*)(ws + WS_GL))[unit];
            bf16x8 Sb[4];
#pragma unroll
            for (int s = 0; s < 4; ++s) Sb[s] = pack2(S[2 * s], S[2 * s + 1]);
            f32x4 vn[4], o[4];
#pragma unroll
            for (int i = 0; i < 4; ++i) { f32x4 p = (f32x4){0.f, 0.f, 0.f, 0.f}; o[i] = (f32x4){0.f, 0.f, 0.f, 0.f};
#pragma unroll
                for (int s = 0; s < 4; ++s) { p = __builtin_amdgcn_mfma_f32_16x16x32_bf16(*(const LAS bf16x8*)(bb + SC_W + (i * 4 + s) * 1024), Sb[s], p, 0, 0, 0);
                    o[i] = __builtin_amdgcn_mfma_f32_16x16x32_bf16(*(const LAS bf16x8*)(bb + SC_QD + (i * 4 + s) * 1024), Sb[s], o[i], 0, 0, 0); }
                vn[i] = *(const LAS f32x4*)(bb + SC_U + i * 1024) - p; }
            bf16x8 vb[2];
            vb[0] = pack2(vn[0], vn[1]); vb[1] = pack2(vn[2], vn[3]);
#pragma unroll
            for (int i = 0; i < 4; ++i)
#pragma unroll
                for (int s = 0; s < 2; ++s) o[i] = __builtin_amdgcn_mfma_f32_16x16x32_bf16(*(const LAS bf16x8*)(bb + SC_QK + (i * 2 + s) * 1024), vb[s], o[i], 0, 0, 0);
#pragma unroll
            for (int j = 0; j < 8; ++j) { S[j] = S[j] * gl;
#pragma unroll
                for (int s = 0; s < 2; ++s) S[j] = __builtin_amdgcn_mfma_f32_16x16x32_bf16(*(const LAS bf16x8*)(bb + SC_KD + (j * 2 + s) * 1024), vb[s], S[j], 0, 0, 0); }
            LAS float* ost = (LAS float*)(lds + SC_OST);
#pragma unroll
            for (int i = 0; i < 4; ++i)
#pragma unroll
                for (int r = 0; r < 4; ++r) ost[(16 * i + 4 * (lane >> 4) + r) * 16 + (lane & 15)] = o[i][r];
            LDS_WAIT();
#pragma unroll
            for (int k = 0; k < 4; ++k) { const int row = 16 * k + (lane >> 2); const f32x4 v = *(const LAS f32x4*)(ost + row * 16 + (lane & 3) * 4);
                *(f32x4*)(GO + ((size_t)b * SEQ + c * CH + row) * GDN_W + h * GDN_D + 16 * sl + (lane & 3) * 4) = v; }
            LDS_WAIT();
        }
        asm volatile("" ::: "memory"); __builtin_amdgcn_s_barrier(); asm volatile("" ::: "memory");
    }
#undef SC_LOAD
}
__device__ __forceinline__ void phase_gdn_post(const Frame& F, const float* GO, const bf16_t* Z, const float* ng, bf16_t* CAT) {
    const int d0 = (F.lane & 7) * 16;
    float gv[16];
#pragma unroll
    for (int e = 0; e < 16; ++e) gv[e] = ng[d0 + e];
    for (int m = F.gw(); m < M_TOK; m += F.ngw()) {
        const float* op = GO + (size_t)m * GDN_W + F.lane * 16; float v[16]; float ss = 0.f;
#pragma unroll
        for (int q = 0; q < 4; ++q) { const f32x4 t = *(const f32x4*)(op + 4 * q); v[4 * q] = t[0]; v[4 * q + 1] = t[1]; v[4 * q + 2] = t[2]; v[4 * q + 3] = t[3]; ss += (t[0] * t[0] + t[1] * t[1]) + (t[2] * t[2] + t[3] * t[3]); }
        ss += __shfl_xor(ss, 1); ss += __shfl_xor(ss, 2); ss += __shfl_xor(ss, 4);
        const float rn = rsqf_(ss * (1.0f / GDN_D) + RMS_EPS);
        const u32x4 z0 = *(const u32x4*)(Z + (size_t)m * GDN_W + F.lane * 16), z1 = *(const u32x4*)(Z + (size_t)m * GDN_W + F.lane * 16 + 8);
        const float zz[16] = {bflo(z0.x), bfhi(z0.x), bflo(z0.y), bfhi(z0.y), bflo(z0.z), bfhi(z0.z), bflo(z0.w), bfhi(z0.w), bflo(z1.x), bfhi(z1.x), bflo(z1.y), bfhi(z1.y), bflo(z1.z), bfhi(z1.z), bflo(z1.w), bfhi(z1.w)};
        float o[16];
#pragma unroll
        for (int e = 0; e < 16; ++e) o[e] = v[e] * rn * gv[e] * siluf_(zz[e]);
        u32x4 w0, w1; w0.x = cvt_pk_bf16(o[0], o[1]); w0.y = cvt_pk_bf16(o[2], o[3]); w0.z = cvt_pk_bf16(o[4], o[5]); w0.w = cvt_pk_bf16(o[6], o[7]);
        w1.x = cvt_pk_bf16(o[8], o[9]); w1.y = cvt_pk_bf16(o[10], o[11]); w1.z = cvt_pk_bf16(o[12], o[13]); w1.w = cvt_pk_bf16(o[14], o[15]);
        bf16_t* cp = CAT + (size_t)m * D_MODEL + 512 + F.lane * 16; *(u32x4*)cp = w0; *(u32x4*)(cp + 8) = w1;
    }
}

struct DiagOrder { int nunits, G, c; __device__ bool next(int i, Unit& u) const { if (c < 0) return false; const long L = (long)i * G + c; if (L >= nunits) return false; u.pm = (int)L; u.pn = (int)L; return true; } };
struct GeoS5Intra {
    const char* U5; const char* KT;
    __device__ __forceinline__ int nt() const { return 16; }
    __device__ __forceinline__ int a_voff(int R, int C) const { return (R * 1024 + C) * 2; }
    __device__ __forceinline__ int b_voff(int R, int C) const { return (((R & 15) * 128 - (R >> 4)) * 16 + C) * 2; }
    __device__ __forceinline__ long a_hstep() const { return (long)128 * 1024 * 2; }
    __device__ __forceinline__ long b_hstep() const { return -256; }
    __device__ __forceinline__ const char* a_base(const Unit& u) const { return U5 + (size_t)u.pm * 256 * 1024 * 2; }
    __device__ __forceinline__ const char* b_base(const Unit& u) const { return KT + (size_t)u.pm * (16 * 128 * 16 * 2) + (63 - 16 * u.pn) * 32; }
};
struct GeoS5Inter {
    const char* HX; const char* QT;
    __device__ __forceinline__ int nt() const { return 4; }
    __device__ __forceinline__ int a_voff(int R, int C) const { return (R * 256 + C) * 2; }
    __device__ __forceinline__ int b_voff(int R, int C) const { return (R * 256 + C) * 2; }
    __device__ __forceinline__ long a_hstep() const { return (long)128 * 256 * 2; }
    __device__ __forceinline__ long b_hstep() const { return (long)128 * 256 * 2; }
    __device__ __forceinline__ const char* a_base(const Unit& u) const { return HX + (size_t)u.pm * 256 * 256 * 2; }
    __device__ __forceinline__ const char* b_base(const Unit& u) const { return QT + ((size_t)u.pm * 4 + u.pn) * 256 * 256 * 2; }
};

#define PHASE_FN static __device__ __forceinline__ void
extern __shared__ __attribute__((aligned(16))) unsigned char lds_raw[];
#define UNI(x) x = __builtin_amdgcn_readfirstlane(x)
__device__ __forceinline__ Frame make_frame() { Frame F; F.lds = (LAS unsigned char*)lds_raw;
    int t = threadIdx.x; asm volatile("" : "+v"(t)); F.tid = t; F.lane = t & 63; F.wave = __builtin_amdgcn_readfirstlane(t >> 6);
    int b = blockIdx.x, g = gridDim.x; asm volatile("" : "+s"(b), "+s"(g)); F.bid = b; F.G = g; return F; }
PHASE_FN ph_convert(int l) { UNI(l); const Frame F = make_frame(); unsigned char* const ws = KWS();
    phase_convert(F, l);
    if (l == 0) phase_x_to_bf16(F, KIN(0), (bf16_t*)(ws + WS_XN)); }
PHASE_FN ph_ffn_up(int sb) { UNI(sb); const Frame F = make_frame(); unsigned char* const ws = KWS();
    pg8::GeoStd g{(const char*)(ws + WS_XN), (const char*)(ws + (sb ? WS_WGU2 : WS_WGU1)), D_MODEL, D_MODEL, D_MODEL};
    pg8::StaticOrder S; S.init(M_TOK, 2 * D_FF, F.G, F.bid); EpiSwiGLU E{(bf16_t*)(ws + WS_H)};
    pg8::gemm_phase<pg8::GeoStd, EpiSwiGLU, pg8::StaticOrder, true>(F.lds, F.wave, g, S, E); }
PHASE_FN ph_ffn_down(int sb, int first) { UNI(sb); UNI(first); const Frame F = make_frame(); unsigned char* const ws = KWS();
    pg8::GeoStd g{(const char*)(ws + WS_H), (const char*)(ws + (sb ? WS_WD2 : WS_WD1)), D_FF, D_FF, D_FF};
    float* out = KOUT();
    pg8::StaticOrder S; S.init(M_TOK, D_MODEL, F.G, F.bid); EpiResid E{first ? KIN(0) : out, out, 0.5f};
    pg8::gemm_phase<pg8::GeoStd, EpiResid, pg8::StaticOrder, true>(F.lds, F.wave, g, S, E); }
PHASE_FN ph_ln(int l, int which) { UNI(l); UNI(which); const Frame F = make_frame(); unsigned char* const ws = KWS();
    const float* g = (which == 0 ? KIN(4) : which == 1 ? KIN(29) : KIN(34)) + l * D_MODEL; const float* b = (which == 0 ? KIN(5) : which == 1 ? KIN(30) : KIN(35)) + l * D_MODEL;
    phase_ln(F, KOUT(), g, b, (bf16_t*)(ws + WS_XN)); }
PHASE_FN ph_inproj() { const Frame F = make_frame(); unsigned char* const ws = KWS();
    pg8::GeoStd g{(const char*)(ws + WS_XN), (const char*)(ws + WS_WIN), D_MODEL, D_MODEL, D_MODEL};
    pg8::StaticOrder S; S.init(M_TOK, N_IN_PAD, F.G, F.bid);
    EpiInproj E{(bf16_t*)(ws + WS_U5), (bf16_t*)(ws + WS_QKV), (bf16_t*)(ws + WS_Z), (bf16_t*)(ws + WS_LX), (bf16_t*)(ws + WS_LG), (float*)(ws + WS_AB)};
    pg8::gemm_phase<pg8::GeoStd, EpiInproj, pg8::StaticOrder, true>(F.lds, F.wave, g, S, E); }
PHASE_FN ph_gdn_prep(int l) { UNI(l); const Frame F = make_frame();
    for (int uu = F.bid; uu < NUNIT / 8; uu += F.G)
        for (int u8 = 0; u8 < 8; ++u8) gdn_prep_unit(F, l, uu * 8 + u8); }
PHASE_FN ph_lru_conv(int l) { UNI(l); const Frame F = make_frame(); unsigned char* const ws = KWS();
    phase_lru_conv(F, (const bf16_t*)(ws + WS_LX), KIN(21) + l * 4 * LRU_W, KIN(22) + l * LRU_W, (bf16_t*)(ws + WS_XC)); }
PHASE_FN ph_s5_state() { const Frame F = make_frame(); unsigned char* const ws = KWS();
    pg8::GeoStd g{(const char*)(ws + WS_U5), (const char*)(ws + WS_PTAB), 1024, 1024, 1024};
    DiagOrder S{32, F.G, F.bid}; EpiS5S E{(float*)(ws + WS_S5S)};
    pg8::gemm_phase<pg8::GeoStd, EpiS5S, DiagOrder, false>(F.lds, F.wave, g, S, E); }
PHASE_FN ph_s5_intra() { const Frame F = make_frame(); unsigned char* const ws = KWS();
    GeoS5Intra g{(const char*)(ws + WS_U5), (const char*)(ws + WS_KTAB)};
    pg8::GroupOrder S{128, 4, F.G, F.bid - 32}; EpiS5Intra E{(float*)(ws + WS_YIN)};
    pg8::gemm_phase<GeoS5Intra, EpiS5Intra, pg8::GroupOrder, false>(F.lds, F.wave, g, S, E); }
PHASE_FN ph_gdn_scan() { const Frame F = make_frame();
    const int xcd = F.bid & 7, q = F.bid >> 3; gdn_scan_wg(F.lds, F.wave, F.lane, xcd * 2 + (q >> 3), q & 7); }
PHASE_FN ph_s5_carry_lru_gates(int l) { UNI(l); const Frame F = make_frame(); unsigned char* const ws = KWS();
    phase_s5_carry((F.bid - 128) * (NWAVES * 64) + F.tid, KIN(7) + l * 2048, KIN(8) + l * 2048, KIN(14) + l * 32, (const float*)(ws + WS_S5S), (bf16_t*)(ws + WS_HEXT));
    pg8::GeoStd g{(const char*)(ws + WS_XC), (const char*)(ws + WS_WLRU), LRU_W, LRU_W, LRU_W};
    pg8::StaticOrder S; S.init(M_TOK, 1024, F.G - 128, F.bid - 128);
    EpiLRU E{(const bf16_t*)(ws + WS_XC), KIN(24) + l * LRU_W, KIN(26) + l * LRU_W, KIN(27) + l * LRU_W, (float*)(ws + WS_LA), (float*)(ws + WS_LB)};
    pg8::gemm_phase<pg8::GeoStd, EpiLRU, pg8::StaticOrder, false>(F.lds, F.wave, g, S, E); }
PHASE_FN ph_gdn_post(int l) { UNI(l); const Frame F = make_frame(); unsigned char* const ws = KWS();
    phase_gdn_post(F, (const float*)(ws + WS_GO), (const bf16_t*)(ws + WS_Z), KIN(20) + l * GDN_D, (bf16_t*)(ws + WS_CAT)); }
PHASE_FN ph_s5_inter(int l) { UNI(l); const Frame F = make_frame(); unsigned char* const ws = KWS();
    GeoS5Inter g{(const char*)(ws + WS_HEXT), (const char*)(ws + WS_QTAB)};
    pg8::GroupOrder S{128, 4, F.G, F.bid}; EpiS5Inter E{(const float*)(ws + WS_YIN), (const bf16_t*)(ws + WS_U5), KIN(13) + l * S5_W, (bf16_t*)(ws + WS_YACT)};
    pg8::gemm_phase<GeoS5Inter, EpiS5Inter, pg8::GroupOrder, false>(F.lds, F.wave, g, S, E); }
PHASE_FN ph_lru_p1() { const Frame F = make_frame(); unsigned char* const ws = KWS();
    phase_lru_p1(F, (const float*)(ws + WS_LA), (const float*)(ws + WS_LB), (float*)(ws + WS_CA), (float*)(ws + WS_CB)); }
PHASE_FN ph_s5_glu(int l) { UNI(l); const Frame F = make_frame(); unsigned char* const ws = KWS();
    pg8::GeoStd g{(const char*)(ws + WS_YACT), (const char*)(ws + WS_WGLU), S5_W, S5_W, S5_W};
    pg8::StaticOrder S; S.init(M_TOK, S5_W, F.G, F.bid); EpiGLU E{(const bf16_t*)(ws + WS_YACT), KIN(16) + l * S5_W, (bf16_t*)(ws + WS_CAT)};
    pg8::gemm_phase<pg8::GeoStd, EpiGLU, pg8::StaticOrder, false>(F.lds, F.wave, g, S, E); }
PHASE_FN ph_lru_p2() { Frame F = make_frame(); unsigned char* const ws = KWS();
    if (F.bid >= F.G - 2) { F.bid -= (F.G - 2); phase_lru_p2(F, (const float*)(ws + WS_CA), (const float*)(ws + WS_CB), (float*)(ws + WS_CIN)); } }
PHASE_FN ph_lru_p3() { const Frame F = make_frame(); unsigned char* const ws = KWS();
    phase_lru_p3(F, (const float*)(ws + WS_LA), (const float*)(ws + WS_LB), (const float*)(ws + WS_CIN), (const bf16_t*)(ws + WS_LG), (bf16_t*)(ws + WS_CAT)); }
PHASE_FN ph_outproj() { const Frame F = make_frame(); unsigned char* const ws = KWS();
    pg8::GeoStd g{(const char*)(ws + WS_CAT), (const char*)(ws + WS_WOUT), D_MODEL, D_MODEL, D_MODEL};
    float* out = KOUT();
    pg8::StaticOrder S; S.init(M_TOK, D_MODEL, F.G, F.bid); EpiResid E{out, out, 1.0f};
    pg8::gemm_phase<pg8::GeoStd, EpiResid, pg8::StaticOrder, true>(F.lds, F.wave, g, S, E); }
PHASE_FN ph_grid_bar() { XcdBarrier b; b.bar = (unsigned*)(KWS() + WS_CTL) + CW_BAR; b.x = xb_xcc_id(); b.st = (volatile LAS unsigned*)((LAS unsigned char*)lds_raw + MISC_OFF) + 8; xcd_barrier(b); }

#ifndef PROBE_CONVERT
#define PROBE_CONVERT 1
#endif
#ifndef PROBE_FFNUP
#define PROBE_FFNUP 1
#endif
#ifndef PROBE_MIXER
#define PROBE_MIXER 1
#endif
__global__ void __launch_bounds__(NWAVES * 64, 2) fwd_kernel(Params Pdummy) {
    LAS unsigned char* lds = (LAS unsigned char*)lds_raw;
    for (int u = threadIdx.x; u < (LDS_BYTES - LDSCTL_OFF) / 4; u += NWAVES * 64) ((LAS unsigned*)(lds + LDSCTL_OFF))[u] = 0u;
    __syncthreads();
    LAS unsigned* st = (LAS unsigned*)(lds + MISC_OFF) + 8;
    unsigned* barw = (unsigned*)(KWS() + WS_CTL) + CW_BAR;
    (void)xcd_barrier_post(barw, (volatile LAS unsigned*)st);
    const int bid = blockIdx.x;
#define GRID_BAR() ph_grid_bar()
    for (int l = 0; l < DEPTH; ++l) {
        for (int rep = 0; rep < PROBE_CONVERT; ++rep) { if (rep) GRID_BAR(); ph_convert(l); }
        GRID_BAR();
        for (int sb = 0; sb < 2; ++sb) {
            for (int rep = 0; rep < PROBE_FFNUP; ++rep) { if (rep) GRID_BAR(); ph_ffn_up(sb); }
            GRID_BAR();
            ph_ffn_down(sb, (l == 0 && sb == 0) ? 1 : 0);
            GRID_BAR();
            ph_ln(l, sb ? 2 : 0);
            GRID_BAR();
            if (sb == 0) {
                ph_inproj();
                GRID_BAR();
                for (int rep = 0; rep < PROBE_MIXER; ++rep) {
                if (rep) GRID_BAR();
                ph_gdn_prep(l);
                ph_lru_conv(l);
                ph_s5_state();
                ph_s5_intra();
                GRID_BAR();
                if (bid < 128) ph_gdn_scan(); else ph_s5_carry_lru_gates(l);
                GRID_BAR();
                ph_gdn_post(l);
                ph_s5_inter(l);
                ph_lru_p1();
                GRID_BAR();
                ph_s5_glu(l);
                ph_lru_p2();
                GRID_BAR();
                ph_lru_p3();
                }
                GRID_BAR();
                ph_outproj();
                GRID_BAR();
                ph_ln(l, 1);
                GRID_BAR();
            }
        }
    }
#undef GRID_BAR
}

extern "C" void kernel_launch(void* const* d_in, const int* in_sizes, int n_in, void* d_out, int out_size, void* d_ws, size_t ws_size, hipStream_t stream) {
    static int grid = 0;
    if (grid == 0) {
        if (n_in != 36 || in_sizes[0] != M_TOK * D_MODEL || out_size != M_TOK * D_MODEL || ws_size < WS_END) { fprintf(stderr, "kernel_launch: unexpected shapes (n_in %d, ws %zu < %zu?)\n", n_in, ws_size, (size_t)WS_END); grid = -1; return; }
        int dev = 0, cus = 0, per_cu = 0;
        if (hipGetDevice(&dev) != hipSuccess || hipDeviceGetAttribute(&cus, hipDeviceAttributeMultiprocessorCount, dev) != hipSuccess) { grid = -1; return; }
        if (hipFuncSetAttribute((const void*)fwd_kernel, hipFuncAttributeMaxDynamicSharedMemorySize, LDS_BYTES) != hipSuccess) { fprintf(stderr, "kernel_launch: hipFuncSetAttribute failed\n"); grid = -1; return; }
        if (hipOccupancyMaxActiveBlocksPerMultiprocessor(&per_cu, (const void*)fwd_kernel, NWAVES * 64, LDS_BYTES) != hipSuccess || per_cu < 1) { fprintf(stderr, "kernel_launch: occupancy query reports %d\n", per_cu); }
        (void)hipGetLastError();
        if (cus < 256) { fprintf(stderr, "kernel_launch: needs 256 CUs, device has %d\n", cus); grid = -1; return; }
        grid = 256;
    }
    if (grid < 0) return;
    (void)hipMemsetAsync((char*)d_ws + WS_CTL, 0, CTL_BYTES, stream);
    Params p{};
    for (int i = 0; i < 36; ++i) p.in[i] = (const float*)d_in[i];
    p.out = (float*)d_out; p.ws = (unsigned char*)d_ws;
    hipLaunchKernelGGL(fwd_kernel, dim3(grid), dim3(NWAVES * 64), LDS_BYTES, stream, p);
}
```

Baseline: 14.57 ms.

## Overlap S5/LRU mixer chain with GDN scan, cheaper weight transpose and tables

Blocks 128-255 now run the S5 carry, S5 inter GEMM, LRU gate GEMM, chunk reductions, GLU and LRU output while blocks 0-127 run the GDN scan. They sync with a sub-barrier instead of the four grid-wide barriers used before. The weight transpose drops the LDS staging and has each lane read 64 strided floats directly. The S5 K/P/Q tables are built with a complex power recurrence over 8 steps and skip zero padding after layer 0. The LRU p2 pass is replaced by each thread recomputing its chunk prefix serially, trading extra reads for fewer barriers, and the layer loop is unrolled into templates.

New measurement: 13.11 ms. 1.11x faster.

```diff
diff --git a/kernel.hip b/kernel.hip
--- a/kernel.hip
+++ b/kernel.hip
@@ -393,6 +393,20 @@
             __builtin_amdgcn_fence(__ATOMIC_ACQUIRE, "agent");
             asm volatile("s_waitcnt vmcnt(0)" ::: "memory");
         }
+    }
+    __syncthreads();
+}
+
+__device__ __forceinline__ void sub_barrier(unsigned* cnt, unsigned target) {
+    asm volatile("s_waitcnt vmcnt(0)" ::: "memory");
+    __syncthreads();
+    if (threadIdx.x == 0) {
+        __builtin_amdgcn_fence(__ATOMIC_RELEASE, "agent");
+        asm volatile("s_waitcnt vmcnt(0)" ::: "memory");
+        (void)xb_add(cnt, 1u);
+        unsigned sp = 0u; while (xb_ld(cnt) < target) { __builtin_amdgcn_s_sleep(1); if (++sp > XB_SPIN_CAP) break; }
+        __builtin_amdgcn_fence(__ATOMIC_ACQUIRE, "agent");
+        asm volatile("s_waitcnt vmcnt(0)" ::: "memory");
     }
     __syncthreads();
 }
@@ -433,7 +447,7 @@
 constexpr size_t WS_CIN = WS_CB + (size_t)NCHT * 512 * 4;
 constexpr size_t WS_CAT = WS_CIN + (size_t)NCHT * 512 * 4;
 constexpr size_t WS_END = WS_CAT + (size_t)M_TOK * D_MODEL * 2;
-constexpr int CW_BAR = 4096;
+constexpr int CW_BAR = 4096, CW_SUB = 8192;
 
 constexpr int RING_BYTES = 131072, LDSCTL_OFF = RING_BYTES, MISC_OFF = LDSCTL_OFF + 320, LDS_BYTES = 147456;
 constexpr int NWAVES = 8;
@@ -460,18 +474,19 @@
 struct MapGU { int half; __device__ __forceinline__ int operator()(int n) const { return 256 * (n >> 7) + 128 * half + (n & 127); } };
 struct MapIn { __device__ __forceinline__ int operator()(int n) const { return n < 4608 ? n : (n < 4624 ? 5632 + (n - 4608) : n - 16); } };
 template <int K, int N, class Map>
-__device__ __forceinline__ void transpose_item(const float* W, bf16_t* WT, LAS float* scr, int item, int lane, const Map map) {
-    const int nblk = (N + 31) >> 5, kb = item / nblk, nb = item - kb * nblk, k0 = 64 * kb, n0 = 32 * nb;
-    const int nn = n0 + (lane & 31); const bool nok = nn < N;
-#pragma unroll 8
-    for (int i = 0; i < 32; ++i) { const int kk = 2 * i + (lane >> 5); scr[kk * 33 + (lane & 31)] = nok ? W[(size_t)(k0 + kk) * N + nn] : 0.f; }
-    LDS_WAIT(); asm volatile("" ::: "memory");
-    const int c = lane & 7;
-#pragma unroll
-    for (int j = 0; j < 4; ++j) { const int n = (lane >> 3) + 8 * j; const LAS float* s = scr + (8 * c) * 33 + n;
-        u32x4 o; o.x = cvt_pk_bf16(s[0 * 33], s[1 * 33]); o.y = cvt_pk_bf16(s[2 * 33], s[3 * 33]); o.z = cvt_pk_bf16(s[4 * 33], s[5 * 33]); o.w = cvt_pk_bf16(s[6 * 33], s[7 * 33]);
-        if (n0 + n < N) *(u32x4*)(WT + (size_t)map(n0 + n) * K + k0 + 8 * c) = o; }
-    LDS_WAIT(); asm volatile("" ::: "memory");
+__device__ __forceinline__ void transpose_item(const float* W, bf16_t* WT, int item, int lane, const Map map) {
+    constexpr int nblk = (N + 63) >> 6;
+    const int kb = item / nblk, nb = item - kb * nblk, k0 = 64 * kb, n = 64 * nb + lane;
+    if (n < N) {
+        const float* p = W + (size_t)k0 * N + n;
+        float v[64];
+#pragma unroll
+        for (int i = 0; i < 64; ++i) v[i] = p[(size_t)i * N];
+        bf16_t* q = WT + (size_t)map(n) * K + k0;
+#pragma unroll
+        for (int j = 0; j < 8; ++j) { u32x4 o; o.x = cvt_pk_bf16(v[8 * j], v[8 * j + 1]); o.y = cvt_pk_bf16(v[8 * j + 2], v[8 * j + 3]); o.z = cvt_pk_bf16(v[8 * j + 4], v[8 * j + 5]); o.w = cvt_pk_bf16(v[8 * j + 6], v[8 * j + 7]);
+            *(u32x4*)(q + 8 * j) = o; }
+    }
 }
 __device__ __forceinline__ void cplx_pow(float lre, float lim, float dt, int d, float& zr, float& zi) {
     const float mag = __expf((float)d * lre * dt);
@@ -488,22 +503,21 @@
 }
 __device__ __forceinline__ void phase_convert(const Frame& F, int l) {
     unsigned char* ws = KWS();
-    LAS float* scr = (LAS float*)(F.lds + F.wave * 8448);
     const int gw = F.gw(), NGW = F.ngw();
-    constexpr int I_GU = (D_MODEL / 64) * (D_FF / 32), I_DN = (D_FF / 64) * (D_MODEL / 32), I_IN = (D_MODEL / 64) * ((D_IN + 31) / 32), I_OUT = (D_MODEL / 64) * (D_MODEL / 32), I_GLU = (512 / 64) * (512 / 32);
+    constexpr int I_GU = (D_MODEL / 64) * (D_FF / 64), I_DN = (D_FF / 64) * (D_MODEL / 64), I_IN = (D_MODEL / 64) * ((D_IN + 63) / 64), I_OUT = (D_MODEL / 64) * (D_MODEL / 64), I_GLU = (512 / 64) * (512 / 64);
     constexpr int NITEMS = 4 * I_GU + 2 * I_DN + I_IN + I_OUT + I_GLU;
     const size_t oGU = (size_t)l * D_MODEL * D_FF, oIN = (size_t)l * D_MODEL * D_IN, oOUT = (size_t)l * D_MODEL * D_MODEL, oGLU = (size_t)l * 512 * 512;
     for (int it = gw; it < NITEMS; it += NGW) {
         int r = it;
-        if (r < I_GU) { transpose_item<D_MODEL, D_FF>(KIN(1) + oGU, (bf16_t*)(ws + WS_WGU1), scr, r, F.lane, MapGU{0}); continue; } r -= I_GU;
-        if (r < I_GU) { transpose_item<D_MODEL, D_FF>(KIN(2) + oGU, (bf16_t*)(ws + WS_WGU1), scr, r, F.lane, MapGU{1}); continue; } r -= I_GU;
-        if (r < I_DN) { transpose_item<D_FF, D_MODEL>(KIN(3) + oGU, (bf16_t*)(ws + WS_WD1), scr, r, F.lane, MapId{}); continue; } r -= I_DN;
-        if (r < I_GU) { transpose_item<D_MODEL, D_FF>(KIN(31) + oGU, (bf16_t*)(ws + WS_WGU2), scr, r, F.lane, MapGU{0}); continue; } r -= I_GU;
-        if (r < I_GU) { transpose_item<D_MODEL, D_FF>(KIN(32) + oGU, (bf16_t*)(ws + WS_WGU2), scr, r, F.lane, MapGU{1}); continue; } r -= I_GU;
-        if (r < I_DN) { transpose_item<D_FF, D_MODEL>(KIN(33) + oGU, (bf16_t*)(ws + WS_WD2), scr, r, F.lane, MapId{}); continue; } r -= I_DN;
-        if (r < I_IN) { transpose_item<D_MODEL, D_IN>(KIN(6) + oIN, (bf16_t*)(ws + WS_WIN), scr, r, F.lane, MapIn{}); continue; } r -= I_IN;
-        if (r < I_OUT) { transpose_item<D_MODEL, D_MODEL>(KIN(28) + oOUT, (bf16_t*)(ws + WS_WOUT), scr, r, F.lane, MapId{}); continue; } r -= I_OUT;
-        transpose_item<512, 512>(KIN(15) + oGLU, (bf16_t*)(ws + WS_WGLU), scr, r, F.lane, MapId{});
+        if (r < I_GU) { transpose_item<D_MODEL, D_FF>(KIN(1) + oGU, (bf16_t*)(ws + WS_WGU1), r, F.lane, MapGU{0}); continue; } r -= I_GU;
+        if (r < I_GU) { transpose_item<D_MODEL, D_FF>(KIN(2) + oGU, (bf16_t*)(ws + WS_WGU1), r, F.lane, MapGU{1}); continue; } r -= I_GU;
+        if (r < I_DN) { transpose_item<D_FF, D_MODEL>(KIN(3) + oGU, (bf16_t*)(ws + WS_WD1), r, F.lane, MapId{}); continue; } r -= I_DN;
+        if (r < I_GU) { transpose_item<D_MODEL, D_FF>(KIN(31) + oGU, (bf16_t*)(ws + WS_WGU2), r, F.lane, MapGU{0}); continue; } r -= I_GU;
+        if (r < I_GU) { transpose_item<D_MODEL, D_FF>(KIN(32) + oGU, (bf16_t*)(ws + WS_WGU2), r, F.lane, MapGU{1}); continue; } r -= I_GU;
+        if (r < I_DN) { transpose_item<D_FF, D_MODEL>(KIN(33) + oGU, (bf16_t*)(ws + WS_WD2), r, F.lane, MapId{}); continue; } r -= I_DN;
+        if (r < I_IN) { transpose_item<D_MODEL, D_IN>(KIN(6) + oIN, (bf16_t*)(ws + WS_WIN), r, F.lane, MapIn{}); continue; } r -= I_IN;
+        if (r < I_OUT) { transpose_item<D_MODEL, D_MODEL>(KIN(28) + oOUT, (bf16_t*)(ws + WS_WOUT), r, F.lane, MapId{}); continue; } r -= I_OUT;
+        transpose_item<512, 512>(KIN(15) + oGLU, (bf16_t*)(ws + WS_WGLU), r, F.lane, MapId{});
     }
     const int gt = F.gt(), NGT = F.ngt();
     { const float* wa = KIN(23) + (size_t)l * 8 * 64 * 64; const float* wx = KIN(25) + (size_t)l * 8 * 64 * 64; bf16_t* WL = (bf16_t*)(ws + WS_WLRU);
@@ -513,33 +527,44 @@
     const float* lre_ = KIN(7) + l * 2048; const float* lim_ = KIN(8) + l * 2048; const float* bre = KIN(9) + (size_t)l * 32768; const float* bim = KIN(10) + (size_t)l * 32768;
     const float* cre = KIN(11) + (size_t)l * 32768; const float* cim = KIN(12) + (size_t)l * 32768; const float* lstep = KIN(14) + l * 32;
     { bf16_t* KT = (bf16_t*)(ws + WS_KTAB);
-      for (int idx = gt; idx < 32 * 16 * 128 * 16; idx += NGT) { const int g = idx >> 15, p = (idx >> 11) & 15, e = (idx >> 4) & 127, q = idx & 15;
-          float acc = 0.f;
-          if (e < 64) { const int d = 63 - e; const float dt = __expf(lstep[g]);
-              for (int n = 0; n < 64; ++n) { const float lre = fminf(lre_[g * 64 + n], -1e-4f), lim = lim_[g * 64 + n];
-                  float zr, zi, cr, ci; cplx_pow(lre, lim, dt, d, zr, zi); s5_coef(lre, lim, dt, cr, ci);
-                  const float br = bre[(g * 64 + n) * 16 + q], bi = bim[(g * 64 + n) * 16 + q];
-                  const float bbr = cr * br - ci * bi, bbi = cr * bi + ci * br;
-                  const float wr_ = zr * bbr - zi * bbi, wi_ = zr * bbi + zi * bbr;
-                  const float c_r = cre[(g * 16 + p) * 64 + n], c_i = cim[(g * 16 + p) * 64 + n];
-                  acc += c_r * wr_ - c_i * wi_; } }
-          KT[idx] = (bf16_t)f2bf(acc); } }
+      for (int idx = gt; idx < 32 * 16 * 8 * 16; idx += NGT) { const int q = idx & 15, d8 = (idx >> 4) & 7, p = (idx >> 7) & 15, g = idx >> 11;
+          float acc[8];
+#pragma unroll
+          for (int dd = 0; dd < 8; ++dd) acc[dd] = 0.f;
+          const float dt = __expf(lstep[g]);
+          for (int n = 0; n < 64; ++n) { const float lre = fminf(lre_[g * 64 + n], -1e-4f), lim = lim_[g * 64 + n];
+              float zr, zi, ar, ai, cr, ci; cplx_pow(lre, lim, dt, 8 * d8, zr, zi); cplx_pow(lre, lim, dt, 1, ar, ai); s5_coef(lre, lim, dt, cr, ci);
+              const float br = bre[(g * 64 + n) * 16 + q], bi = bim[(g * 64 + n) * 16 + q];
+              const float bbr = cr * br - ci * bi, bbi = cr * bi + ci * br;
+              float wr_ = zr * bbr - zi * bbi, wi_ = zr * bbi + zi * bbr;
+              const float c_r = cre[(g * 16 + p) * 64 + n], c_i = cim[(g * 16 + p) * 64 + n];
+#pragma unroll
+              for (int dd = 0; dd < 8; ++dd) { acc[dd] += c_r * wr_ - c_i * wi_; const float t = wr_ * ar - wi_ * ai; wi_ = wr_ * ai + wi_ * ar; wr_ = t; } }
+#pragma unroll
+          for (int dd = 0; dd < 8; ++dd) KT[(((size_t)g * 16 + p) * 128 + (63 - 8 * d8 - dd)) * 16 + q] = (bf16_t)f2bf(acc[dd]); }
+      if (l == 0) for (int idx = gt; idx < 32 * 16 * 64 * 2; idx += NGT) { const int gp = idx >> 7, r = idx & 127; *(u32x4*)(KT + ((size_t)gp * 128 + 64) * 16 + r * 8) = (u32x4){0u, 0u, 0u, 0u}; } }
     { bf16_t* PT = (bf16_t*)(ws + WS_PTAB);
-      for (int idx = gt; idx < 32 * 128 * 1024; idx += NGT) { const int g = idx >> 17, r = (idx >> 10) & 127, k = idx & 1023, n = r >> 1, ri = r & 1, s = k >> 4, q = k & 15;
+      for (int idx = gt; idx < 32 * 64 * 8 * 16; idx += NGT) { const int q = idx & 15, s8 = (idx >> 4) & 7, n = (idx >> 7) & 63, g = idx >> 13;
           const float dt = __expf(lstep[g]); const float lre = fminf(lre_[g * 64 + n], -1e-4f), lim = lim_[g * 64 + n];
-          float zr, zi, cr, ci; cplx_pow(lre, lim, dt, 63 - s, zr, zi); s5_coef(lre, lim, dt, cr, ci);
+          float zr, zi, ar, ai, cr, ci; cplx_pow(lre, lim, dt, 56 - 8 * s8, zr, zi); cplx_pow(lre, lim, dt, 1, ar, ai); s5_coef(lre, lim, dt, cr, ci);
           const float br = bre[(g * 64 + n) * 16 + q], bi = bim[(g * 64 + n) * 16 + q];
           const float bbr = cr * br - ci * bi, bbi = cr * bi + ci * br;
-          const float v = ri ? (zr * bbi + zi * bbr) : (zr * bbr - zi * bbi);
-          PT[((size_t)g * 256 + r) * 1024 + k] = (bf16_t)f2bf(v); } }
+          float wr_ = zr * bbr - zi * bbi, wi_ = zr * bbi + zi * bbr;
+#pragma unroll
+          for (int ss = 7; ss >= 0; --ss) { const int s = 8 * s8 + ss;
+              PT[((size_t)g * 256 + 2 * n) * 1024 + s * 16 + q] = (bf16_t)f2bf(wr_); PT[((size_t)g * 256 + 2 * n + 1) * 1024 + s * 16 + q] = (bf16_t)f2bf(wi_);
+              const float t = wr_ * ar - wi_ * ai; wi_ = wr_ * ai + wi_ * ar; wr_ = t; } } }
     { bf16_t* QT = (bf16_t*)(ws + WS_QTAB);
-      for (int idx = gt; idx < 32 * 1024 * 256; idx += NGT) { const int g = idx >> 18, row = (idx >> 8) & 1023, r = idx & 255, t = row >> 4, p = row & 15;
-          float v = 0.f;
-          if (r < 128) { const int n = r >> 1, ri = r & 1; const float dt = __expf(lstep[g]); const float lre = fminf(lre_[g * 64 + n], -1e-4f), lim = lim_[g * 64 + n];
-              float zr, zi; cplx_pow(lre, lim, dt, t + 1, zr, zi);
-              const float c_r = cre[(g * 16 + p) * 64 + n], c_i = cim[(g * 16 + p) * 64 + n];
-              v = ri ? -(c_r * zi + c_i * zr) : (c_r * zr - c_i * zi); }
-          QT[idx] = (bf16_t)f2bf(v); } }
+      for (int idx = gt; idx < 32 * 16 * 8 * 64; idx += NGT) { const int n = idx & 63, t8 = (idx >> 6) & 7, p = (idx >> 9) & 15, g = idx >> 13;
+          const float dt = __expf(lstep[g]); const float lre = fminf(lre_[g * 64 + n], -1e-4f), lim = lim_[g * 64 + n];
+          float zr, zi, ar, ai; cplx_pow(lre, lim, dt, 8 * t8 + 1, zr, zi); cplx_pow(lre, lim, dt, 1, ar, ai);
+          const float c_r = cre[(g * 16 + p) * 64 + n], c_i = cim[(g * 16 + p) * 64 + n];
+          float wr_ = c_r * zr - c_i * zi, wi_ = c_r * zi + c_i * zr;
+#pragma unroll
+          for (int tt = 0; tt < 8; ++tt) { const int t = 8 * t8 + tt;
+              *(unsigned*)(QT + ((size_t)g * 1024 + t * 16 + p) * 256 + 2 * n) = cvt_pk_bf16(wr_, -wi_);
+              const float tmp = wr_ * ar - wi_ * ai; wi_ = wr_ * ai + wi_ * ar; wr_ = tmp; } }
+      if (l == 0) for (int idx = gt; idx < 32 * 1024 * 16; idx += NGT) { const int row = idx >> 4, r = idx & 15; *(u32x4*)(QT + (size_t)row * 256 + 128 + r * 8) = (u32x4){0u, 0u, 0u, 0u}; } }
 }
 __device__ __forceinline__ void phase_x_to_bf16(const Frame& F, const float* x, bf16_t* XN) {
     const size_t n8 = (size_t)M_TOK * D_MODEL / 8;
@@ -582,37 +607,27 @@
         *(u32x4*)(XC + (size_t)row * LRU_W + c8) = w;
     }
 }
-__device__ __forceinline__ void phase_lru_p1(const Frame& F, const float* LA, const float* LB, float* CA, float* CB) {
-    for (int it = F.gt(); it < NCHT * LRU_W; it += F.ngt()) {
-        const int bc = it >> 9, ch = it & 511; const size_t base = (size_t)bc * CH * LRU_W + ch;
-        float A = 1.f, B = 0.f;
-#pragma unroll 8
-        for (int t = 0; t < CH; ++t) { const float a = LA[base + (size_t)t * LRU_W], b = LB[base + (size_t)t * LRU_W]; B = a * B + b; A *= a; }
-        CA[it] = A; CB[it] = B;
-    }
-}
-__device__ __forceinline__ void phase_lru_p2(const Frame& F, const float* CA, const float* CB, float* CIN) {
-    const int it = F.gt();
-    if (it < BATCH * LRU_W) { const int b = it >> 9, ch = it & 511; float h = 0.f;
-        for (int c0 = 0; c0 < NCH; c0 += 16) { float av[16], bv[16];
-#pragma unroll
-            for (int k = 0; k < 16; ++k) { const int o = (b * NCH + c0 + k) * LRU_W + ch; av[k] = CA[o]; bv[k] = CB[o]; }
-#pragma unroll
-            for (int k = 0; k < 16; ++k) { const int o = (b * NCH + c0 + k) * LRU_W + ch; CIN[o] = h; h = av[k] * h + bv[k]; } } }
-}
-__device__ __forceinline__ void phase_lru_p3(const Frame& F, const float* LA, const float* LB, const float* CIN, const bf16_t* LG, bf16_t* CAT) {
-    for (int it = F.gt(); it < NCHT * LRU_W; it += F.ngt()) {
-        const int bc = it >> 9, ch = it & 511; const size_t row0 = (size_t)bc * CH;
-        float h = CIN[it];
+__device__ __forceinline__ void lru_p1_tile(int tid, int pm, int pn, const float* LA, const float* LB, float* CA, float* CB) {
+    const int bc = pm * 4 + (tid >> 7), ch = pn * 128 + (tid & 127); const size_t base = (size_t)bc * CH * LRU_W + ch;
+    float A = 1.f, B = 0.f;
+#pragma unroll 16
+    for (int t = 0; t < CH; ++t) { const float a = LA[base + (size_t)t * LRU_W], b = LB[base + (size_t)t * LRU_W]; B = a * B + b; A *= a; }
+    CA[bc * LRU_W + ch] = A; CB[bc * LRU_W + ch] = B;
+}
+__device__ __forceinline__ void phase_lru_p3(int gt, int ngt, const float* LA, const float* LB, const float* CA, const float* CB, const bf16_t* LG, bf16_t* CAT) {
+    for (int it = gt; it < NCHT * LRU_W; it += ngt) {
+        const int bc = it >> 9, ch = it & 511, b = bc >> 7, c = bc & (NCH - 1); const size_t row0 = (size_t)bc * CH;
+        float h = 0.f;
+        for (int cc = 0; cc < c; ++cc) { const int o = (b * NCH + cc) * LRU_W + ch; h = CA[o] * h + CB[o]; }
 #pragma unroll 8
         for (int t = 0; t < CH; ++t) { const size_t row = row0 + t; h = LA[row * LRU_W + ch] * h + LB[row * LRU_W + ch];
             const float gt_ = bf2f(LG[row * LRU_W + ch]); CAT[row * D_MODEL + 1536 + ch] = (bf16_t)f2bf(h * gelu_tanh(gt_)); }
     }
 }
 
-__device__ __forceinline__ void phase_s5_carry(int tix, const float* lre_, const float* lim_, const float* lstep, const float* S5S, bf16_t* HEXT) {
-    if (tix < 0 || tix >= BATCH * 32 * 64) return;
-    const int b = tix >> 11, g = (tix >> 6) & 31, n = tix & 63;
+__device__ __forceinline__ void s5_carry_group(int g, int tix, const float* lre_, const float* lim_, const float* lstep, const float* S5S, bf16_t* HEXT) {
+    if (tix >= BATCH * 64) return;
+    const int b = tix >> 6, n = tix & 63;
     const float dt = __expf(lstep[g]); const float lre = fminf(lre_[g * 64 + n], -1e-4f), lim = lim_[g * 64 + n];
     float ar, ai; cplx_pow(lre, lim, dt, 64, ar, ai);
     float hr = 0.f, hi = 0.f;
@@ -914,28 +929,34 @@
     pg8::gemm_phase<GeoS5Intra, EpiS5Intra, pg8::GroupOrder, false>(F.lds, F.wave, g, S, E); }
 PHASE_FN ph_gdn_scan() { const Frame F = make_frame();
     const int xcd = F.bid & 7, q = F.bid >> 3; gdn_scan_wg(F.lds, F.wave, F.lane, xcd * 2 + (q >> 3), q & 7); }
-PHASE_FN ph_s5_carry_lru_gates(int l) { UNI(l); const Frame F = make_frame(); unsigned char* const ws = KWS();
-    phase_s5_carry((F.bid - 128) * (NWAVES * 64) + F.tid, KIN(7) + l * 2048, KIN(8) + l * 2048, KIN(14) + l * 32, (const float*)(ws + WS_S5S), (bf16_t*)(ws + WS_HEXT));
-    pg8::GeoStd g{(const char*)(ws + WS_XC), (const char*)(ws + WS_WLRU), LRU_W, LRU_W, LRU_W};
-    pg8::StaticOrder S; S.init(M_TOK, 1024, F.G - 128, F.bid - 128);
-    EpiLRU E{(const bf16_t*)(ws + WS_XC), KIN(24) + l * LRU_W, KIN(26) + l * LRU_W, KIN(27) + l * LRU_W, (float*)(ws + WS_LA), (float*)(ws + WS_LB)};
-    pg8::gemm_phase<pg8::GeoStd, EpiLRU, pg8::StaticOrder, false>(F.lds, F.wave, g, S, E); }
+struct OwnGroupOrder { int g; __device__ bool next(int i, Unit& u) const { if (i >= 4) return false; u.pm = g; u.pn = i; return true; } };
+PHASE_FN ph_chain_a(int l) { UNI(l); const Frame F = make_frame(); unsigned char* const ws = KWS();
+    const int w = F.bid - 128;
+    if (w < 32) {
+        s5_carry_group(w, F.tid, KIN(7) + l * 2048, KIN(8) + l * 2048, KIN(14) + l * 32, (const float*)(ws + WS_S5S), (bf16_t*)(ws + WS_HEXT));
+        asm volatile("s_waitcnt vmcnt(0)" ::: "memory"); __syncthreads();
+        GeoS5Inter g{(const char*)(ws + WS_HEXT), (const char*)(ws + WS_QTAB)};
+        OwnGroupOrder S{w}; EpiS5Inter E{(const float*)(ws + WS_YIN), (const bf16_t*)(ws + WS_U5), KIN(13) + l * S5_W, (bf16_t*)(ws + WS_YACT)};
+        pg8::gemm_phase<GeoS5Inter, EpiS5Inter, OwnGroupOrder, false>(F.lds, F.wave, g, S, E);
+    } else {
+        pg8::GeoStd g{(const char*)(ws + WS_XC), (const char*)(ws + WS_WLRU), LRU_W, LRU_W, LRU_W};
+        pg8::StaticOrder S; S.init(M_TOK, 1024, 96, w - 32);
+        EpiLRU E{(const bf16_t*)(ws + WS_XC), KIN(24) + l * LRU_W, KIN(26) + l * LRU_W, KIN(27) + l * LRU_W, (float*)(ws + WS_LA), (float*)(ws + WS_LB)};
+        pg8::gemm_phase<pg8::GeoStd, EpiLRU, pg8::StaticOrder, false>(F.lds, F.wave, g, S, E);
+        asm volatile("s_waitcnt vmcnt(0)" ::: "memory"); __syncthreads();
+        Unit u; for (int i = 0; S.next(i, u); ++i) lru_p1_tile(F.tid, u.pm, u.pn, (const float*)(ws + WS_LA), (const float*)(ws + WS_LB), (float*)(ws + WS_CA), (float*)(ws + WS_CB));
+    }
+    sub_barrier((unsigned*)(ws + WS_CTL) + CW_SUB + 64 * l, 128u);
+}
+PHASE_FN ph_chain_b(int l) { UNI(l); const Frame F = make_frame(); unsigned char* const ws = KWS();
+    const int w = F.bid - 128;
+    {   pg8::GeoStd g{(const char*)(ws + WS_YACT), (const char*)(ws + WS_WGLU), S5_W, S5_W, S5_W};
+        pg8::StaticOrder S; S.init(M_TOK, S5_W, 128, w); EpiGLU E{(const bf16_t*)(ws + WS_YACT), KIN(16) + l * S5_W, (bf16_t*)(ws + WS_CAT)};
+        pg8::gemm_phase<pg8::GeoStd, EpiGLU, pg8::StaticOrder, false>(F.lds, F.wave, g, S, E); }
+    phase_lru_p3(w * (NWAVES * 64) + F.tid, 128 * NWAVES * 64, (const float*)(ws + WS_LA), (const float*)(ws + WS_LB), (const float*)(ws + WS_CA), (const float*)(ws + WS_CB), (const bf16_t*)(ws + WS_LG), (bf16_t*)(ws + WS_CAT));
+}
 PHASE_FN ph_gdn_post(int l) { UNI(l); const Frame F = make_frame(); unsigned char* const ws = KWS();
     phase_gdn_post(F, (const float*)(ws + WS_GO), (const bf16_t*)(ws + WS_Z), KIN(20) + l * GDN_D, (bf16_t*)(ws + WS_CAT)); }
-PHASE_FN ph_s5_inter(int l) { UNI(l); const Frame F = make_frame(); unsigned char* const ws = KWS();
-    GeoS5Inter g{(const char*)(ws + WS_HEXT), (const char*)(ws + WS_QTAB)};
-    pg8::GroupOrder S{128, 4, F.G, F.bid}; EpiS5Inter E{(const float*)(ws + WS_YIN), (const bf16_t*)(ws + WS_U5), KIN(13) + l * S5_W, (bf16_t*)(ws + WS_YACT)};
-    pg8::gemm_phase<GeoS5Inter, EpiS5Inter, pg8::GroupOrder, false>(F.lds, F.wave, g, S, E); }
-PHASE_FN ph_lru_p1() { const Frame F = make_frame(); unsigned char* const ws = KWS();
-    phase_lru_p1(F, (const float*)(ws + WS_LA), (const float*)(ws + WS_LB), (float*)(ws + WS_CA), (float*)(ws + WS_CB)); }
-PHASE_FN ph_s5_glu(int l) { UNI(l); const Frame F = make_frame(); unsigned char* const ws = KWS();
-    pg8::GeoStd g{(const char*)(ws + WS_YACT), (const char*)(ws + WS_WGLU), S5_W, S5_W, S5_W};
-    pg8::StaticOrder S; S.init(M_TOK, S5_W, F.G, F.bid); EpiGLU E{(const bf16_t*)(ws + WS_YACT), KIN(16) + l * S5_W, (bf16_t*)(ws + WS_CAT)};
-    pg8::gemm_phase<pg8::GeoStd, EpiGLU, pg8::StaticOrder, false>(F.lds, F.wave, g, S, E); }
-PHASE_FN ph_lru_p2() { Frame F = make_frame(); unsigned char* const ws = KWS();
-    if (F.bid >= F.G - 2) { F.bid -= (F.G - 2); phase_lru_p2(F, (const float*)(ws + WS_CA), (const float*)(ws + WS_CB), (float*)(ws + WS_CIN)); } }
-PHASE_FN ph_lru_p3() { const Frame F = make_frame(); unsigned char* const ws = KWS();
-    phase_lru_p3(F, (const float*)(ws + WS_LA), (const float*)(ws + WS_LB), (const float*)(ws + WS_CIN), (const bf16_t*)(ws + WS_LG), (bf16_t*)(ws + WS_CAT)); }
 PHASE_FN ph_outproj() { const Frame F = make_frame(); unsigned char* const ws = KWS();
     pg8::GeoStd g{(const char*)(ws + WS_CAT), (const char*)(ws + WS_WOUT), D_MODEL, D_MODEL, D_MODEL};
     float* out = KOUT();
@@ -952,6 +973,42 @@
 #ifndef PROBE_MIXER
 #define PROBE_MIXER 1
 #endif
+#define GRID_BAR() ph_grid_bar()
+#define REPEAT(N, stmt) do { stmt; if constexpr ((N) > 1) { GRID_BAR(); stmt; } } while (0)
+template <int L, int SB> __device__ __forceinline__ void half_layer(int bid) {
+    REPEAT(PROBE_FFNUP, ph_ffn_up(SB));
+    GRID_BAR();
+    ph_ffn_down(SB, (L == 0 && SB == 0) ? 1 : 0);
+    GRID_BAR();
+    ph_ln(L, SB ? 2 : 0);
+    GRID_BAR();
+    if constexpr (SB == 0) {
+        ph_inproj();
+        GRID_BAR();
+#define MIXER_BODY do { \
+          \
+        ph_gdn_prep(L); ph_lru_conv(L); ph_s5_state(); ph_s5_intra(); \
+        GRID_BAR(); \
+          \
+        if (bid < 128) ph_gdn_scan(); else { ph_chain_a(L); ph_chain_b(L); } \
+        GRID_BAR(); \
+          \
+        ph_gdn_post(L); } while (0)
+        REPEAT(PROBE_MIXER, MIXER_BODY);
+#undef MIXER_BODY
+        GRID_BAR();
+        ph_outproj();
+        GRID_BAR();
+        ph_ln(L, 1);
+        GRID_BAR();
+    }
+}
+template <int L> __device__ __forceinline__ void layer(int bid) {
+    REPEAT(PROBE_CONVERT, ph_convert(L));
+    GRID_BAR();
+    half_layer<L, 0>(bid);
+    half_layer<L, 1>(bid);
+}
 __global__ void __launch_bounds__(NWAVES * 64, 2) fwd_kernel(Params Pdummy) {
     LAS unsigned char* lds = (LAS unsigned char*)lds_raw;
     for (int u = threadIdx.x; u < (LDS_BYTES - LDSCTL_OFF) / 4; u += NWAVES * 64) ((LAS unsigned*)(lds + LDSCTL_OFF))[u] = 0u;
@@ -959,49 +1016,10 @@
     LAS unsigned* st = (LAS unsigned*)(lds + MISC_OFF) + 8;
     unsigned* barw = (unsigned*)(KWS() + WS_CTL) + CW_BAR;
     (void)xcd_barrier_post(barw, (volatile LAS unsigned*)st);
-    const int bid = blockIdx.x;
-#define GRID_BAR() ph_grid_bar()
-    for (int l = 0; l < DEPTH; ++l) {
-        for (int rep = 0; rep < PROBE_CONVERT; ++rep) { if (rep) GRID_BAR(); ph_convert(l); }
-        GRID_BAR();
-        for (int sb = 0; sb < 2; ++sb) {
-            for (int rep = 0; rep < PROBE_FFNUP; ++rep) { if (rep) GRID_BAR(); ph_ffn_up(sb); }
-            GRID_BAR();
-            ph_ffn_down(sb, (l == 0 && sb == 0) ? 1 : 0);
-            GRID_BAR();
-            ph_ln(l, sb ? 2 : 0);
-            GRID_BAR();
-            if (sb == 0) {
-                ph_inproj();
-                GRID_BAR();
-                for (int rep = 0; rep < PROBE_MIXER; ++rep) {
-                if (rep) GRID_BAR();
-                ph_gdn_prep(l);
-                ph_lru_conv(l);
-                ph_s5_state();
-                ph_s5_intra();
-                GRID_BAR();
-                if (bid < 128) ph_gdn_scan(); else ph_s5_carry_lru_gates(l);
-                GRID_BAR();
-                ph_gdn_post(l);
-                ph_s5_inter(l);
-                ph_lru_p1();
-                GRID_BAR();
-                ph_s5_glu(l);
-                ph_lru_p2();
-                GRID_BAR();
-                ph_lru_p3();
-                }
-                GRID_BAR();
-                ph_outproj();
-                GRID_BAR();
-                ph_ln(l, 1);
-                GRID_BAR();
-            }
-        }
-    }
+    int bid = blockIdx.x; asm volatile("" : "+s"(bid));
+    layer<0>(bid); layer<1>(bid); layer<2>(bid); layer<3>(bid);
+}
 #undef GRID_BAR
-}
 
 extern "C" void kernel_launch(void* const* d_in, const int* in_sizes, int n_in, void* d_out, int out_size, void* d_ws, size_t ws_size, hipStream_t stream) {
     static int grid = 0;
```
